# Optimization experiments

Hardware: AMD Instinct MI355X
Metric: run time of the kernel (lower is better)

Reference implementation:

```python
"""Two layers of a hybrid parallel-branch backbone for a diffusion / flow-matching generator.

Inputs:
  x      (BATCH, SEQ, D_MODEL)      noisy latent tokens on a flattened grid of width GRID_W
  c      (BATCH, D_MODEL)           per-sample conditioning vector (timestep + pooled condition)
  ctx    (BATCH, CTX_LEN, D_MODEL)  context tokens, an un-noised prefix sharing the trunk weights
  c_ctx  (D_MODEL,)                 learned constant modulation vector for context tokens
  per-layer parameters stacked on a leading DEPTH axis.
Output:
  (BATCH, SEQ, D_MODEL) latent stream after DEPTH layers.

Each layer: adaLN(RMSNorm(.)) -> ONE combined input projection whose columns are split among
  A: differential attention (4 heads, QK-norm, 2-D axial rotary on latent tokens)
  B: FNet-style 2-D Fourier mixing per channel group (+ per-group linear map)
  C: gMLP spatial gating unit over 128-token chunks (bidirectional, per head group)
each branch times SiLU(gate path), projected to D_MODEL, merged by per-channel sigmoid gates
computed from the input, then ONE output projection and an adaLN-gated residual.
"""
import math
import jax, jax.numpy as jnp
from jax import lax

D_MODEL = 1024
BATCH = 2
SEQ = 8192
DEPTH = 2

CTX_LEN = 256
GRID_W = 64

A_HEADS = 4
A_QK_DIM = 64
A_V_DIM = 2 * A_QK_DIM
A_WIDTH = A_HEADS * A_V_DIM
B_GROUPS = 4
B_GROUP_DIM = 64
B_WIDTH = B_GROUPS * B_GROUP_DIM
C_GROUPS = 4
C_GROUP_DIM = 64
C_WIDTH = C_GROUPS * C_GROUP_DIM
CHUNK = 128

N_BRANCH = 3
Q_BLOCK = 128
ROPE_BASE = 10000.0
AXIS_DIM = A_QK_DIM // 2
EPS = 1e-6

OFF_Q = 0
OFF_K = OFF_Q + A_WIDTH
OFF_V = OFF_K + A_WIDTH
OFF_F = OFF_V + A_WIDTH
OFF_U = OFF_F + B_WIDTH
OFF_VC = OFF_U + C_WIDTH
OFF_GATE = OFF_VC + C_WIDTH
GATE_WIDTH = A_WIDTH + B_WIDTH + C_WIDTH
OFF_MERGE = OFF_GATE + GATE_WIDTH
IN_WIDTH = OFF_MERGE + N_BRANCH * D_MODEL


def rms_norm(x, g):
    xf = x.astype(jnp.float32)
    y = xf * lax.rsqrt(jnp.mean(xf * xf, axis=-1, keepdims=True) + EPS)
    return (y * g.astype(jnp.float32)).astype(x.dtype)


def axial_rope_tables(n_tok):
    n_rows = n_tok // GRID_W
    row = jnp.repeat(jnp.arange(n_rows), GRID_W).astype(jnp.float32)
    col = jnp.tile(jnp.arange(GRID_W), n_rows).astype(jnp.float32)
    freqs = ROPE_BASE ** (-jnp.arange(0, AXIS_DIM, 2, dtype=jnp.float32) / AXIS_DIM)
    ang_r = row[:, None] * freqs
    ang_c = col[:, None] * freqs
    ang = jnp.concatenate([ang_r, ang_r, ang_c, ang_c], axis=-1)
    return jnp.cos(ang), jnp.sin(ang)


def rotate_half_axial(x):
    xs = x.reshape(x.shape[:-1] + (2, 2, AXIS_DIM // 2))
    x1, x2 = xs[..., 0, :], xs[..., 1, :]
    return jnp.stack([-x2, x1], axis=-2).reshape(x.shape)


def apply_rope(t, cos, sin):
    cos = cos[None, :, None, None, :].astype(t.dtype)
    sin = sin[None, :, None, None, :].astype(t.dtype)
    return t * cos + rotate_half_axial(t) * sin


def diff_attend(q, k, v, lam):
    s = jnp.einsum('bqhcd,bkhcd->bhcqk', q, k).astype(jnp.float32) * (A_QK_DIM ** -0.5)
    a = jax.nn.softmax(s, axis=-1)
    w = a[:, :, 0] - lam * a[:, :, 1]
    return jnp.einsum('bhqk,bkhe->bqhe', w.astype(v.dtype), v)


def blocked_latent_attention(q, k, v, lam):
    b, n = q.shape[:2]
    qb = q.reshape(b, n // Q_BLOCK, Q_BLOCK, A_HEADS, 2, A_QK_DIM).swapaxes(0, 1)
    ob = lax.map(lambda blk: diff_attend(blk, k, v, lam), qb)
    return ob.swapaxes(0, 1).reshape(b, n, A_HEADS, A_V_DIM)


def fourier_mix(f, w_f, b_f):
    b, n, _ = f.shape
    fg = f.reshape(b, n, B_GROUPS, B_GROUP_DIM).astype(jnp.float32)
    fr = jnp.fft.fft2(fg, axes=(1, 3), norm="ortho").real.astype(f.dtype)
    y = jnp.einsum('bngc,gcd->bngd', fr, w_f) + b_f
    return y.reshape(b, n, B_WIDTH)


def chunk_sgu(u, vc, ln_g, ln_b, w_s, b_s):
    b, n, _ = vc.shape
    vf = vc.astype(jnp.float32)
    mu = jnp.mean(vf, axis=-1, keepdims=True)
    var = jnp.mean(jnp.square(vf - mu), axis=-1, keepdims=True)
    vn = ((vf - mu) * lax.rsqrt(var + EPS) * ln_g.astype(jnp.float32)
          + ln_b.astype(jnp.float32)).astype(vc.dtype)
    vn = vn.reshape(b, n // CHUNK, CHUNK, C_GROUPS, C_GROUP_DIM)
    s = jnp.einsum('gpq,bnqgc->bnpgc', w_s, vn) + b_s.T[:, :, None]
    return u * s.reshape(b, n, C_WIDTH)


def merge_branches(p, o_a, w_f, b_f, ln_g, ln_b, w_s, b_s, w_br_a, w_br_b, w_br_c, w_out):
    o_b = fourier_mix(p[..., OFF_F:OFF_U], w_f, b_f)
    o_c = chunk_sgu(p[..., OFF_U:OFF_VC], p[..., OFF_VC:OFF_GATE], ln_g, ln_b, w_s, b_s)
    gate = jax.nn.silu(p[..., OFF_GATE:OFF_MERGE])
    ya = (o_a * gate[..., :A_WIDTH]) @ w_br_a
    yb = (o_b * gate[..., A_WIDTH:A_WIDTH + B_WIDTH]) @ w_br_b
    yc = (o_c * gate[..., A_WIDTH + B_WIDTH:]) @ w_br_c
    m = jax.nn.sigmoid(p[..., OFF_MERGE:])
    y = (m[..., :D_MODEL] * ya + m[..., D_MODEL:2 * D_MODEL] * yb
         + m[..., 2 * D_MODEL:] * yc)
    return y @ w_out


def setup_inputs(seed: int = 0) -> dict:
    key = jax.random.key(seed)
    ks = jax.random.split(key, 28)
    L, D = DEPTH, D_MODEL

    def nrm(k, shape, scale):
        return jax.random.normal(k, shape, jnp.float32) * scale

    return {
        "x": nrm(ks[0], (BATCH, SEQ, D), 1.0),
        "c": nrm(ks[1], (BATCH, D), 1.0),
        "ctx": nrm(ks[2], (BATCH, CTX_LEN, D), 1.0),
        "c_ctx": nrm(ks[3], (D,), 1.0),
        "w_ada": nrm(ks[4], (L, D, 3 * D), 0.5 * D ** -0.5),
        "b_ada": nrm(ks[5], (L, 3 * D), 0.02),
        "g_norm": 1.0 + nrm(ks[6], (L, D), 0.02),
        "w_in": nrm(ks[7], (L, D, IN_WIDTH), D ** -0.5),
        "g_q": 1.0 + nrm(ks[8], (L, A_QK_DIM), 0.02),
        "g_k": 1.0 + nrm(ks[9], (L, A_QK_DIM), 0.02),
        "lam_q1": nrm(ks[10], (L, A_QK_DIM), 0.1),
        "lam_k1": nrm(ks[11], (L, A_QK_DIM), 0.1),
        "lam_q2": nrm(ks[12], (L, A_QK_DIM), 0.1),
        "lam_k2": nrm(ks[13], (L, A_QK_DIM), 0.1),
        "g_sub": 1.0 + nrm(ks[14], (L, A_V_DIM), 0.02),
        "w_f": nrm(ks[15], (L, B_GROUPS, B_GROUP_DIM, B_GROUP_DIM), B_GROUP_DIM ** -0.5),
        "b_f": nrm(ks[16], (L, B_GROUPS, B_GROUP_DIM), 0.02),
        "ln_g": 1.0 + nrm(ks[17], (L, C_WIDTH), 0.02),
        "ln_b": nrm(ks[18], (L, C_WIDTH), 0.02),
        "w_s": nrm(ks[19], (L, C_GROUPS, CHUNK, CHUNK), CHUNK ** -0.5),
        "b_s": 1.0 + nrm(ks[20], (L, C_GROUPS, CHUNK), 0.02),
        "w_br_a": nrm(ks[21], (L, A_WIDTH, D), A_WIDTH ** -0.5),
        "w_br_b": nrm(ks[22], (L, B_WIDTH, D), B_WIDTH ** -0.5),
        "w_br_c": nrm(ks[23], (L, C_WIDTH, D), C_WIDTH ** -0.5),
        "w_out": nrm(ks[24], (L, D, D), D ** -0.5),
    }


def reference(x, c, ctx, c_ctx, w_ada, b_ada, g_norm, w_in, g_q, g_k,
              lam_q1, lam_k1, lam_q2, lam_k2, g_sub, w_f, b_f, ln_g, ln_b,
              w_s, b_s, w_br_a, w_br_b, w_br_c, w_out):
    b, n, _ = x.shape
    n_ctx = ctx.shape[1]
    cos, sin = axial_rope_tables(n)
    for l in range(DEPTH):
        last = l == DEPTH - 1
        lam_init = 0.8 - 0.6 * math.exp(-0.3 * l)
        lam = (jnp.exp(jnp.sum(lam_q1[l].astype(jnp.float32) * lam_k1[l].astype(jnp.float32)))
               - jnp.exp(jnp.sum(lam_q2[l].astype(jnp.float32) * lam_k2[l].astype(jnp.float32)))
               + lam_init)

        shift, scale, gate = jnp.split(jax.nn.silu(c) @ w_ada[l] + b_ada[l], 3, axis=-1)
        shift_c, scale_c, gate_c = jnp.split(jax.nn.silu(c_ctx) @ w_ada[l] + b_ada[l], 3, axis=-1)
        h = rms_norm(x, g_norm[l]) * (1.0 + scale[:, None, :]) + shift[:, None, :]
        h_ctx = rms_norm(ctx, g_norm[l]) * (1.0 + scale_c) + shift_c

        if last:
            kv_ctx = h_ctx @ w_in[l][:, OFF_K:OFF_F]
        else:
            p_ctx = h_ctx @ w_in[l]
            kv_ctx = p_ctx[..., OFF_K:OFF_F]
        k_ctx = rms_norm(kv_ctx[..., :A_WIDTH].reshape(b, n_ctx, A_HEADS, 2, A_QK_DIM), g_k[l])
        v_ctx = kv_ctx[..., A_WIDTH:].reshape(b, n_ctx, A_HEADS, A_V_DIM)

        p = h @ w_in[l]
        q = apply_rope(rms_norm(p[..., OFF_Q:OFF_K].reshape(b, n, A_HEADS, 2, A_QK_DIM), g_q[l]), cos, sin)
        k = apply_rope(rms_norm(p[..., OFF_K:OFF_V].reshape(b, n, A_HEADS, 2, A_QK_DIM), g_k[l]), cos, sin)
        v = p[..., OFF_V:OFF_F].reshape(b, n, A_HEADS, A_V_DIM)
        k_all = jnp.concatenate([k, k_ctx], axis=1)
        v_all = jnp.concatenate([v, v_ctx], axis=1)
        o_a = blocked_latent_attention(q, k_all, v_all, lam)
        o_a = (rms_norm(o_a, g_sub[l]) * (1.0 - lam_init)).reshape(b, n, A_WIDTH)
        out = merge_branches(p, o_a, w_f[l], b_f[l], ln_g[l], ln_b[l], w_s[l], b_s[l],
                             w_br_a[l], w_br_b[l], w_br_c[l], w_out[l])

        if not last:
            q_c = rms_norm(p_ctx[..., OFF_Q:OFF_K].reshape(b, n_ctx, A_HEADS, 2, A_QK_DIM), g_q[l])
            o_ac = diff_attend(q_c, k_ctx, v_ctx, lam)
            o_ac = (rms_norm(o_ac, g_sub[l]) * (1.0 - lam_init)).reshape(b, n_ctx, A_WIDTH)
            out_c = merge_branches(p_ctx, o_ac, w_f[l], b_f[l], ln_g[l], ln_b[l], w_s[l], b_s[l],
                                   w_br_a[l], w_br_b[l], w_br_c[l], w_out[l])
            ctx = ctx + gate_c * out_c

        x = x + gate[:, None, :] * out
    return x
```

## Files before the change

kernel.hip:

```cpp
#include <hip/hip_runtime.h>
#include <cstdio>
#include <cstdint>

#ifndef MK_N_LAUNCHES
#define MK_N_LAUNCHES 1
#endif

#define LAS __attribute__((address_space(3)))
#define GAS __attribute__((address_space(1)))
typedef unsigned short bf16_t;
typedef short bf16x8 __attribute__((ext_vector_type(8)));
typedef short s16x4 __attribute__((ext_vector_type(4)));
typedef float f32x4 __attribute__((ext_vector_type(4)));
typedef float f32x2 __attribute__((ext_vector_type(2)));
typedef float f32x16 __attribute__((ext_vector_type(16)));
typedef unsigned u32x4 __attribute__((ext_vector_type(4)));
typedef unsigned u32x2 __attribute__((ext_vector_type(2)));

constexpr int DM = 1024, BATCH = 2, SEQ = 8192, NCTX = 256, DEPTH = 2;
constexpr int MLAT = BATCH * SEQ, MCTX = BATCH * NCTX, MT = MLAT + MCTX;
constexpr int NKEY = SEQ + NCTX, NKT = NKEY / 64;
constexpr int INW = 6400;
constexpr int OFF_Q = 0, OFF_K = 512, OFF_V = 1024, OFF_F = 1536, OFF_U = 1792, OFF_VC = 2048, OFF_GATE = 2304, OFF_MERGE = 3328;
constexpr int NPHYS = 6656;
constexpr float EPS = 1e-6f;
constexpr float QSCALE = 0.125f * 1.4426950408889634f;

constexpr size_t KiB = 1024, MiB = 1u << 20;
constexpr size_t WS_CTL = 0, CTL_ZERO_BYTES = 64 * KiB;
constexpr size_t WS_MODP = 1 * MiB;
constexpr size_t WS_MODF = WS_MODP + 2304 * KiB;
constexpr size_t WS_ROPE = WS_MODF + 72 * KiB;
constexpr size_t WS_TW = WS_ROPE + 16 * KiB;
constexpr size_t WS_LAM = WS_TW + 64 * KiB;
constexpr size_t WS_C128 = WS_LAM + 1 * KiB;
constexpr size_t WS_S128 = WS_C128 + 32 * KiB;
constexpr size_t WS_T64 = WS_S128 + 32 * KiB;
constexpr size_t WS_TC256 = WS_T64 + 16 * KiB;
constexpr size_t WS_WSIMG = WS_TC256 + 256 * KiB;
constexpr size_t WS_SMALL_END = WS_WSIMG + 256 * KiB;
static_assert(WS_SMALL_END <= 5 * MiB, "small tables");
constexpr size_t WS_WIN = 5 * MiB;
constexpr size_t WS_WBR = 31 * MiB;
constexpr size_t WS_WOUT = 35 * MiB;
constexpr size_t WS_CTX1 = 39 * MiB;
constexpr size_t WS_H = 41 * MiB;
constexpr size_t WS_A = 74 * MiB;
constexpr size_t WS_R = 107 * MiB;
constexpr size_t SZ_QG = (size_t)MT * 512 * 2, SZ_KIMG = (size_t)BATCH * 4 * NKT * 16384, SZ_Z2 = (size_t)MT * 512 * 2, SZ_UG = (size_t)MT * 256 * 2, SZ_GS = (size_t)MT * 768 * 2;
constexpr size_t WS_QG = WS_R, WS_KIMG = WS_QG + SZ_QG, WS_VIMG = WS_KIMG + SZ_KIMG, WS_Z2 = WS_VIMG + SZ_KIMG, WS_UG = WS_Z2 + SZ_Z2, WS_VC = WS_UG + SZ_UG, WS_GS = WS_VC + SZ_UG;
constexpr size_t WS_MS = WS_R;
constexpr size_t WS_END = WS_GS + SZ_GS;
static_assert(WS_R + (size_t)MT * 3072 * 2 <= 256 * MiB && WS_END <= 256 * MiB, "d_ws map");

__device__ __forceinline__ unsigned f2bf(float f) { unsigned u = __builtin_bit_cast(unsigned, f); return (u + 0x7fffu + ((u >> 16) & 1u)) >> 16; }
__device__ __forceinline__ unsigned pk2(float lo, float hi) { return f2bf(lo) | (f2bf(hi) << 16); }
__device__ __forceinline__ unsigned cvt_pk_bf16(float lo, float hi) { unsigned r; asm volatile("v_cvt_pk_bf16_f32 %0, %1, %2" : "=v"(r) : "v"(lo), "v"(hi)); return r; }
__device__ __forceinline__ float bf2f(unsigned short v) { return __builtin_bit_cast(float, (unsigned)v << 16); }
__device__ __forceinline__ float bflo(unsigned w) { return __builtin_bit_cast(float, w << 16); }
__device__ __forceinline__ float bfhi(unsigned w) { return __builtin_bit_cast(float, w & 0xffff0000u); }
__device__ __forceinline__ float fast_sigmoid(float x) { return __builtin_amdgcn_rcpf(1.0f + __builtin_amdgcn_exp2f(-1.4426950408889634f * x)); }
__device__ __forceinline__ float fast_silu(float x) { return x * fast_sigmoid(x); }
__device__ __forceinline__ int crow(int r, int hi) { return (r & 3) + 8 * (r >> 2) + 4 * hi; }
__host__ __device__ __forceinline__ int perm32(int rho) { const int n = rho >> 4, i = rho & 15; return 8 * (i >> 2) + 4 * n + (i & 3); }
__host__ __device__ __forceinline__ int invperm32(int c) { return 16 * ((c >> 2) & 1) + 4 * (c >> 3) + (c & 3); }
#define LDS_WAIT() asm volatile("s_waitcnt lgkmcnt(0)" ::: "memory")
#define VM_WAIT() asm volatile("s_waitcnt vmcnt(0)" ::: "memory")

namespace pg8 {
constexpr int BM = 256, BK = 64, HALF = 128, HTB = HALF * BK * 2  , STAGE_BYTES = 8 * HTB;
__host__ __device__ __forceinline__ int lds_byte(int r, int c) { const int st = (r >> 4) * 2 + (c >> 5), rr = r & 15, cc = c & 31, ob = rr * 64 + cc * 2; return st * 1024 + (ob ^ (((ob >> 9) & 1) << 5)); }
__host__ __device__ __forceinline__ void stage_rc(int b, int& R, int& C) { const int st = b / 1024, sb = b % 1024, swz = sb ^ (((sb >> 9) & 1) << 5); R = (st >> 1) * 16 + swz / 64; C = (st & 1) * 32 + (swz % 64) / 2; }

struct Unit { int pm, pn, seg; };
struct Gemm { const bf16_t* A; const bf16_t* Bt; int lda, ldb; int k0_0, k0_1, k0_2; int nt_0, nt_1, nt_2; };

template <class Epi, class Sched, bool ALIGN_EPI = false, bool SP2 = false>
__device__ __forceinline__ void gemm_phase(LAS unsigned char* lds, const Gemm g, const Sched& S, const Epi& E, const int tid) {
    const int wid = __builtin_amdgcn_readfirstlane(tid >> 6), lane = tid & 63, wr = wid >> 2, wc = wid & 3, fr = lane & 15, fq = lane >> 4;
    unsigned voffA[2], voffB[2];
#pragma unroll
    for (int i = 0; i < 2; ++i) { int R, C; stage_rc(tid * 16 + i * 8192, R, C); voffA[i] = (unsigned)(R * g.lda + C) * 2u; voffB[i] = (unsigned)(R * g.ldb + C) * 2u; }
    const size_t kstep = (size_t)(BK * 2);
    const size_t hstepA = (size_t)HALF * g.lda * 2, hstepB = (size_t)HALF * g.ldb * 2;
    const size_t tstepA = 2 * hstepA, tstepB = 2 * hstepB;
    const unsigned ldsw = (unsigned)wid * 1024u;
    const int aoff = lds_byte(wr * 64 + fr, fq * 8), boff = lds_byte(wc * 32 + fr, fq * 8);
#define PG8_SA(b, h) (((b) * 2 + (h)) * HTB)
#define PG8_SB(b, h) ((4 + (b) * 2 + (h)) * HTB)
#define PG8_STAGE(bufoff, gbase, voff) do { _Pragma("unroll") for (int _i = 0; _i < 2; ++_i) \
        __builtin_amdgcn_global_load_lds((const unsigned*)((const char*)(gbase) + (voff)[_i]), (LAS unsigned*)(lds + (bufoff) + ldsw + _i * 8192), 16, 0, 0); } while (0)
#define PG8_LDA(dst, b, h) do { _Pragma("unroll") for (int m = 0; m < 4; ++m) _Pragma("unroll") for (int k = 0; k < 2; ++k) dst[m][k] = *(const LAS bf16x8*)(lds + PG8_SA(b, h) + aoff + m * 2048 + k * 1024); } while (0)
#define PG8_LDB(dst, b, h) do { _Pragma("unroll") for (int n = 0; n < 2; ++n) _Pragma("unroll") for (int k = 0; k < 2; ++k) dst[n][k] = *(const LAS bf16x8*)(lds + PG8_SB(b, h) + boff + n * 2048 + k * 1024); } while (0)
#define PG8_MMA(ai, bj, At, Bt) do { __builtin_amdgcn_s_setprio(1); _Pragma("unroll") for (int m = 0; m < 4; ++m) _Pragma("unroll") for (int n = 0; n < 2; ++n) _Pragma("unroll") for (int k = 0; k < 2; ++k) \
        acc[ai][bj][m][n] = __builtin_amdgcn_mfma_f32_16x16x32_bf16(Bt[n][k], At[m][k], acc[ai][bj][m][n], 0, 0, 0); __builtin_amdgcn_s_setprio(0); } while (0)
#define PG8_WAIT_V(n) asm volatile("s_waitcnt vmcnt(" #n ")" ::: "memory")
#define PG8_WAIT_L(n) asm volatile("s_waitcnt lgkmcnt(" #n ")" ::: "memory")
#define PG8_BAR __builtin_amdgcn_s_barrier()
#define PG8_SCHED __builtin_amdgcn_sched_barrier(0)
#define PG8_K0(u) ((u).seg == 0 ? g.k0_0 : ((u).seg == 1 ? g.k0_1 : g.k0_2))
#define PG8_NT(u) ((u).seg == 0 ? g.nt_0 : ((u).seg == 1 ? g.nt_1 : g.nt_2))
#define PG8_UA(u) ((const char*)g.A + (size_t)(u).pm * tstepA + (size_t)PG8_K0(u) * 2)
#define PG8_UB(u) ((const char*)g.Bt + (size_t)(u).pn * tstepB + (size_t)PG8_K0(u) * 2)
    Unit cur, nxt; int ui = 0;
    if (!S.next(0, cur)) return;
    f32x4 acc[2][2][4][2];
#pragma unroll
    for (int a = 0; a < 2; ++a)
#pragma unroll
        for (int b = 0; b < 2; ++b)
#pragma unroll
            for (int m = 0; m < 4; ++m)
#pragma unroll
                for (int n = 0; n < 2; ++n) acc[a][b][m][n] = (f32x4){0.f, 0.f, 0.f, 0.f};
    bf16x8 At[4][2], B0[2][2], B1[2][2];
    const char* cA = PG8_UA(cur); const char* cB = PG8_UB(cur); int nt = PG8_NT(cur);
    if constexpr (SP2) {
        PG8_STAGE(PG8_SB(0, 0), cB, voffB); PG8_STAGE(PG8_SB(0, 1), cB + hstepB, voffB); PG8_STAGE(PG8_SA(0, 0), cA, voffA); PG8_STAGE(PG8_SA(0, 1), cA + hstepA, voffA);
        if (wr == 1) PG8_BAR;
        PG8_WAIT_V(2); PG8_BAR;
        PG8_STAGE(PG8_SB(1, 0), cB + kstep, voffB); PG8_STAGE(PG8_SA(1, 0), cA + kstep, voffA); PG8_STAGE(PG8_SB(1, 1), cB + hstepB + kstep, voffB);
        PG8_WAIT_V(6); PG8_BAR;
    } else {
        PG8_STAGE(PG8_SB(0, 0), cB, voffB); PG8_STAGE(PG8_SA(0, 0), cA, voffA); PG8_STAGE(PG8_SB(0, 1), cB + hstepB, voffB); PG8_STAGE(PG8_SA(0, 1), cA + hstepA, voffA);
        if (wr == 1) PG8_BAR;
        PG8_WAIT_V(4); PG8_BAR;
        PG8_STAGE(PG8_SB(1, 0), cB + kstep, voffB); PG8_STAGE(PG8_SA(1, 0), cA + kstep, voffA); PG8_STAGE(PG8_SB(1, 1), cB + hstepB + kstep, voffB);
        PG8_WAIT_V(6); PG8_BAR;
    }
    for (;;) {
        const bool has_next = S.next(ui + 1, nxt);
        const char* nA = has_next ? PG8_UA(nxt) : cA; const char* nB = has_next ? PG8_UB(nxt) : cB;
        for (int t = 0; t < nt; t += 2) {
            const bool last = (t == nt - 2);
            const char* a1 = cA + (size_t)(t + 1) * kstep;
            const char* a2 = last ? nA : cA + (size_t)(t + 2) * kstep; const char* b2 = last ? nB : cB + (size_t)(t + 2) * kstep;
            const char* a3 = a2 + kstep; const char* b3 = b2 + kstep;
            if constexpr (SP2) {
            PG8_LDB(B0, 0, 0); PG8_LDB(B1, 0, 1); PG8_SCHED; PG8_LDA(At, 0, 0); PG8_STAGE(PG8_SA(1, 1), a1 + hstepA, voffA);
            PG8_WAIT_V(8); PG8_WAIT_L(0); PG8_BAR; PG8_MMA(0, 0, At, B0); PG8_MMA(0, 1, At, B1); PG8_BAR; PG8_SCHED;
            PG8_LDA(At, 0, 1); PG8_STAGE(PG8_SB(0, 0), b2, voffB); PG8_STAGE(PG8_SB(0, 1), b2 + hstepB, voffB); PG8_STAGE(PG8_SA(0, 0), a2, voffA);
            PG8_WAIT_V(8); PG8_WAIT_L(0); PG8_BAR; PG8_MMA(1, 0, At, B0); PG8_MMA(1, 1, At, B1); PG8_BAR; PG8_SCHED;
            PG8_LDB(B0, 1, 0); PG8_LDB(B1, 1, 1); PG8_SCHED; PG8_LDA(At, 1, 0); PG8_STAGE(PG8_SA(0, 1), a2 + hstepA, voffA);
            PG8_WAIT_V(8); PG8_WAIT_L(0); PG8_BAR; PG8_MMA(0, 0, At, B0); PG8_MMA(0, 1, At, B1); PG8_BAR; PG8_SCHED;
            PG8_LDA(At, 1, 1); PG8_STAGE(PG8_SB(1, 0), b3, voffB); PG8_STAGE(PG8_SB(1, 1), b3 + hstepB, voffB); PG8_STAGE(PG8_SA(1, 0), a3, voffA);
            PG8_WAIT_V(8); PG8_WAIT_L(0); PG8_BAR; PG8_MMA(1, 0, At, B0); PG8_MMA(1, 1, At, B1); PG8_BAR; PG8_SCHED;
            } else {
            PG8_LDB(B0, 0, 0); PG8_SCHED; PG8_LDA(At, 0, 0); PG8_STAGE(PG8_SA(1, 1), a1 + hstepA, voffA);
            PG8_WAIT_L(8); PG8_BAR; PG8_WAIT_L(0); PG8_MMA(0, 0, At, B0); PG8_BAR; PG8_SCHED;
            PG8_LDB(B1, 0, 1); PG8_STAGE(PG8_SB(0, 0), b2, voffB);
            PG8_BAR; PG8_WAIT_L(0); PG8_MMA(0, 1, At, B1); PG8_BAR;
            PG8_LDA(At, 0, 1); PG8_STAGE(PG8_SA(0, 0), a2, voffA);
            PG8_BAR; PG8_WAIT_L(0); PG8_MMA(1, 0, At, B0); PG8_BAR; PG8_SCHED;
            PG8_STAGE(PG8_SB(0, 1), b2 + hstepB, voffB);
            PG8_WAIT_V(6); PG8_BAR; PG8_MMA(1, 1, At, B1); PG8_BAR;
            PG8_LDB(B0, 1, 0); PG8_SCHED; PG8_LDA(At, 1, 0); PG8_STAGE(PG8_SA(0, 1), a2 + hstepA, voffA);
            PG8_WAIT_L(8); PG8_BAR; PG8_WAIT_L(0); PG8_MMA(0, 0, At, B0); PG8_BAR; PG8_SCHED;
            PG8_LDB(B1, 1, 1); PG8_STAGE(PG8_SB(1, 0), b3, voffB);
            PG8_BAR; PG8_WAIT_L(0); PG8_MMA(0, 1, At, B1); PG8_BAR;
            PG8_LDA(At, 1, 1); PG8_STAGE(PG8_SA(1, 0), a3, voffA);
            PG8_BAR; PG8_WAIT_L(0); PG8_MMA(1, 0, At, B0); PG8_BAR; PG8_SCHED;
            PG8_STAGE(PG8_SB(1, 1), b3 + hstepB, voffB);
            PG8_WAIT_V(6); PG8_BAR; PG8_MMA(1, 1, At, B1); PG8_BAR;
            }
        }
        if constexpr (ALIGN_EPI) { if (wr == 0) PG8_BAR; }
        E(acc, cur, wr, wc, fr, fq);
        if (!has_next) break;
#pragma unroll
        for (int a = 0; a < 2; ++a)
#pragma unroll
            for (int b = 0; b < 2; ++b)
#pragma unroll
                for (int m = 0; m < 4; ++m)
#pragma unroll
                    for (int n = 0; n < 2; ++n) acc[a][b][m][n] = (f32x4){0.f, 0.f, 0.f, 0.f};
        cur = nxt; cA = nA; cB = nB; nt = PG8_NT(cur); ++ui;
        if constexpr (ALIGN_EPI) { if (wr == 1) PG8_BAR; }
    }
    PG8_WAIT_V(0);
    if constexpr (!ALIGN_EPI) { if (wr == 0) PG8_BAR; }
    PG8_BAR;
#undef PG8_SA
#undef PG8_SB
#undef PG8_STAGE
#undef PG8_LDA
#undef PG8_LDB
#undef PG8_MMA
#undef PG8_WAIT_V
#undef PG8_WAIT_L
#undef PG8_BAR
#undef PG8_SCHED
#undef PG8_K0
#undef PG8_NT
#undef PG8_UA
#undef PG8_UB
}
}

#define XB_TMO      128
#define XB_XCNT(j)  (256  + 64 * (j))
#define XB_XSUB(j)  (1280 + 64 * (j))
#define XB_XGEN(j)  (2304 + 64 * (j))
#define XB_TOP      3328
#define XB_TOPGEN   3392
#define XCD_BAR_WORDS 3456
#define XB_SPIN_CAP (1u << 18)
__device__ __forceinline__ unsigned xb_ld(unsigned* p)              { return __hip_atomic_load(p, __ATOMIC_RELAXED, __HIP_MEMORY_SCOPE_AGENT); }
__device__ __forceinline__ unsigned xb_add(unsigned* p, unsigned v) { return __hip_atomic_fetch_add(p, v, __ATOMIC_RELAXED, __HIP_MEMORY_SCOPE_AGENT); }
__device__ __forceinline__ unsigned xb_xcc_id() { return (unsigned)__builtin_amdgcn_s_getreg((3 << 11) | 20) & 0xFu; }
#define XB_SPIN(cond, bar) do { unsigned _sp = 0; while (cond) { __builtin_amdgcn_s_sleep(1); \
    if ((++_sp & 255u) == 0u) { if (xb_ld(&(bar)[XB_TMO])) break; if (_sp > XB_SPIN_CAP) { atomicAdd(&(bar)[XB_TMO], 1u); break; } } } } while (0)
struct XcdBarrier { unsigned* bar; unsigned x; volatile LAS unsigned* st; };
__device__ __forceinline__ XcdBarrier xcd_barrier_post(unsigned* bar, volatile LAS unsigned* st) {
    XcdBarrier b; b.bar = bar; b.x = xb_xcc_id(); b.st = st;
    if (threadIdx.x == 0) (void)xb_add(&bar[XB_XCNT(b.x)], 1u);
    return b;
}
__device__ __forceinline__ void xcd_barrier_complete(unsigned* bar, unsigned x, unsigned& nloc, unsigned& nx) {
    const unsigned G = gridDim.x * gridDim.y * gridDim.z;
    unsigned sum, cnt, mine, sp = 0u;
    for (;;) {
        sum = 0u; cnt = 0u; mine = 0u;
#pragma unroll
        for (unsigned j = 0; j < 16; ++j) { const unsigned c = xb_ld(&bar[XB_XCNT(j)]); sum += c; cnt += (c > 0u) ? 1u : 0u; mine = (j == x) ? c : mine; }
        if (sum == G) break;
        __builtin_amdgcn_s_sleep(1);
        if ((++sp & 255u) == 0u) { if (xb_ld(&bar[XB_TMO])) break; if (sp > XB_SPIN_CAP) { atomicAdd(&bar[XB_TMO], 1u); break; } }
    }
    nloc = mine > 0u ? mine : 1u; nx = cnt > 0u ? cnt : 1u;
}
__device__ __forceinline__ void xcd_barrier(const XcdBarrier& b) {
    asm volatile("s_waitcnt vmcnt(0)" ::: "memory");
    __syncthreads();
    if (threadIdx.x == 0) {
        unsigned* bar = b.bar;
        __builtin_amdgcn_s_waitcnt(0);
        unsigned nloc = b.st[0], nx = b.st[1];
        if (nloc == 0u) { xcd_barrier_complete(bar, b.x, nloc, nx); b.st[0] = nloc; b.st[1] = nx; }
        const unsigned old = xb_add(&bar[XB_XSUB(b.x)], 1u);
        const unsigned gen = old / nloc;
        if (old + 1u == (gen + 1u) * nloc) {
            __builtin_amdgcn_fence(__ATOMIC_RELEASE, "agent");
            asm volatile("s_waitcnt vmcnt(0)" ::: "memory");
            const unsigned og = xb_add(&bar[XB_TOP], 1u);
            const unsigned tg = og / nx;
            if (og + 1u == (tg + 1u) * nx) xb_add(&bar[XB_TOPGEN], 1u);
            else XB_SPIN(xb_ld(&bar[XB_TOPGEN]) == tg, bar);
            __builtin_amdgcn_fence(__ATOMIC_ACQUIRE, "agent");
            xb_add(&bar[XB_XGEN(b.x)], 1u);
            asm volatile("s_waitcnt vmcnt(0)" ::: "memory");
        } else {
            XB_SPIN(xb_ld(&bar[XB_XGEN(b.x)]) == gen, bar);
            __builtin_amdgcn_fence(__ATOMIC_ACQUIRE, "agent");
            asm volatile("s_waitcnt vmcnt(0)" ::: "memory");
        }
    }
    __syncthreads();
}

constexpr int NWAVES = 8, NTHREADS = 512, GRID = 256;
constexpr int LDS_BYTES = 147456;
constexpr int MISC_OFF = 131072 + 320;
constexpr int CW_BAR = 4096;

struct Args {
    const float* in[25];
    float* out; unsigned char* ws;
    int ph_lo, ph_hi;
};

struct Frame {
    LAS unsigned char* lds;
    int tid, lane, wave, vcu;
    const float* const* in;
    float* out; unsigned char* ws;
};
enum { I_X = 0, I_C, I_CTX, I_CCTX, I_WADA, I_BADA, I_GNORM, I_WIN, I_GQ, I_GK, I_LQ1, I_LK1, I_LQ2, I_LK2, I_GSUB, I_WF, I_BF, I_LNG, I_LNB, I_WS, I_BS, I_WBRA, I_WBRB, I_WBRC, I_WOUT };

__device__ __forceinline__ void transpose_item(const float* W, int ldw, int k0, int lcol0, bool perm, bf16_t* dst, int ldd, int prow0, int dcol0, LAS float* scr, int lane) {
#pragma unroll 8
    for (int i = 0; i < 32; ++i) { const int kk = 2 * i + (lane >> 5); scr[kk * 33 + (lane & 31)] = W[(size_t)(k0 + kk) * ldw + lcol0 + (lane & 31)]; }
    LDS_WAIT(); asm volatile("" ::: "memory");
    const int c = lane & 7;
#pragma unroll
    for (int j = 0; j < 4; ++j) { const int n = (lane >> 3) + 8 * j; const int jn = perm ? perm32(n) : n; const LAS float* s = scr + (8 * c) * 33 + jn;
        u32x4 o; o.x = pk2(s[0 * 33], s[1 * 33]); o.y = pk2(s[2 * 33], s[3 * 33]); o.z = pk2(s[4 * 33], s[5 * 33]); o.w = pk2(s[6 * 33], s[7 * 33]);
        *(GAS u32x4*)(dst + (size_t)(prow0 + n) * ldd + dcol0 + k0 + 8 * c) = o; }
    LDS_WAIT(); asm volatile("" ::: "memory");
}
__device__ __forceinline__ bool win_block_map(int pb, int& lcol, bool& perm) {
    const int tile = pb >> 3, w = pb & 7, bj = w >> 2, wc = w & 3;
    if (tile < 2) { lcol = OFF_Q + (4 * (tile & 1) + wc) * 64 + 32 * bj; perm = false; return true; }
    if (tile < 4) { lcol = OFF_K + (4 * (tile & 1) + wc) * 64 + 32 * bj; perm = false; return true; }
    perm = true;
    if (tile < 6) { lcol = OFF_V + 256 * (tile - 4) + 32 * w; return true; }
    if (tile < 8) return false;
    if (tile < 10) { lcol = (bj == 0 ? OFF_U : OFF_GATE + 768) + 128 * (tile - 8) + 32 * wc; return true; }
    if (tile == 10) { lcol = OFF_VC + 32 * w; return true; }
    if (tile < 14) { lcol = OFF_GATE + 256 * (tile - 11) + 32 * w; return true; }
    lcol = OFF_MERGE + 256 * (tile - 14) + 32 * w; return true;
}
__device__ __forceinline__ float cos2pi(int a, int n) { return cospif(2.0f * (float)a / (float)n); }
__device__ __forceinline__ float sin2pi(int a, int n) { return sinpif(2.0f * (float)a / (float)n); }

__device__ __forceinline__ void ph0_prologue(const Args& a, LAS unsigned char* lds, int tid, int lane, int wave, int vcu) {
    unsigned char* ws = a.ws;
    const int gw = vcu * NWAVES + wave, NGW = GRID * NWAVES;
    const int gt = vcu * NTHREADS + tid, NGT = GRID * NTHREADS;
    {
        LAS float* scr = (LAS float*)(lds + wave * 16384);
        constexpr int I_WIN_N = DEPTH * 208 * 16;
        constexpr int I_BR_N = DEPTH * 32 * 16;
        constexpr int I_OUT_N = DEPTH * 32 * 16;
        for (int it = gw; it < I_WIN_N + I_BR_N + I_OUT_N; it += NGW) {
            int r = it;
            if (r < I_WIN_N) {
                const int l = r / (208 * 16), q = r % (208 * 16), pb = q >> 4, kb = q & 15; int lcol; bool perm;
                if (!win_block_map(pb, lcol, perm)) continue;
                transpose_item(a.in[I_WIN] + (size_t)l * DM * INW, INW, 64 * kb, lcol, perm, (bf16_t*)(ws + WS_WIN) + (size_t)l * NPHYS * DM, DM, 32 * pb, 0, scr, lane);
                continue;
            }
            r -= I_WIN_N;
            if (r < I_BR_N) {
                const int l = r / 512, q = r % 512, pb = q >> 4, kb = q & 15;
                const float* W; int ksrc;
                if (kb < 8) { W = a.in[I_WBRA] + (size_t)l * 512 * DM; ksrc = 64 * kb; } else if (kb < 12) { W = a.in[I_WBRB] + (size_t)l * 256 * DM; ksrc = 64 * (kb - 8); } else { W = a.in[I_WBRC] + (size_t)l * 256 * DM; ksrc = 64 * (kb - 12); }
                transpose_item(W, DM, ksrc, 32 * pb, true, (bf16_t*)(ws + WS_WBR) + (size_t)l * DM * DM, DM, 32 * pb, 64 * kb - ksrc, scr, lane);
                continue;
            }
            r -= I_BR_N;
            { const int l = r / 512, q = r % 512, pb = q >> 4, kb = q & 15;
              transpose_item(a.in[I_WOUT] + (size_t)l * DM * DM, DM, 64 * kb, 32 * pb, false, (bf16_t*)(ws + WS_WOUT) + (size_t)l * DM * DM, DM, 32 * pb, 0, scr, lane); }
        }
    }
    __syncthreads();
    {
        LAS float* Wb = (LAS float*)lds;
        LAS float* Tt = Wb + 64 * 65;
        LAS float* Wf = Tt + 64 * 2 * 65;
        LAS float* tc = Wf + 64 * 65;
        for (int it = vcu; it < DEPTH * 4 * 16; it += GRID) {
            const int l = it / 64, g = (it >> 4) & 3, kb = it & 15;
            const float* win = a.in[I_WIN] + (size_t)l * DM * INW; const float* wf = a.in[I_WF] + (size_t)(l * 4 + g) * 64 * 64;
            for (int e = tid; e < 4096; e += NTHREADS) { const int r = e >> 6, c = e & 63; Wb[r * 65 + c] = win[(size_t)(64 * kb + r) * INW + OFF_F + 64 * g + c]; Wf[r * 65 + c] = wf[r * 64 + c]; }
            if (tid < 64) { tc[tid] = cos2pi(tid, 64); tc[64 + tid] = sin2pi(tid, 64); }
            __syncthreads();
            for (int e = tid; e < 64 * 128; e += NTHREADS) { const int k = e >> 7, ri = (e >> 6) & 1, cp = e & 63; float s = 0.f;
                for (int c = 0; c < 64; ++c) s += Wb[k * 65 + c] * tc[ri * 64 + ((c * cp) & 63)];
                Tt[(k * 2 + ri) * 65 + cp] = ri ? -s : s; }
            __syncthreads();
            bf16_t* dst = (bf16_t*)(ws + WS_WIN) + (size_t)l * NPHYS * DM;
            for (int e = tid; e < 128 * 64; e += NTHREADS) { const int k = e & 63, rd = e >> 6, ri = rd >> 6, d = rd & 63; float s = 0.f;
                for (int cp = 0; cp < 64; ++cp) s += Tt[(k * 2 + ri) * 65 + cp] * Wf[cp * 65 + d];
                const int ch = 64 * g + d, prow = 6 * 256 + ri * 256 + (ch & ~31) + invperm32(ch & 31);
                dst[(size_t)prow * DM + 64 * kb + k] = (bf16_t)f2bf(s); }
            __syncthreads();
        }
    }
    {
        float* ropec = (float*)(ws + WS_ROPE); float* ropes = ropec + 2048;
        for (int e = gt; e < 2048; e += NGT) { const int pos = e >> 4, f = e & 15; const float freq = powf(10000.0f, -(float)(2 * f) / 32.0f); const float ang = (float)pos * freq; ropec[e] = cosf(ang); ropes[e] = sinf(ang); }
        f32x2* tw = (f32x2*)(ws + WS_TW);
        for (int e = gt; e < 8192; e += NGT) tw[e] = (f32x2){cos2pi(e, 8192), sin2pi(e, 8192)};
        bf16_t* c128 = (bf16_t*)(ws + WS_C128); bf16_t* s128 = (bf16_t*)(ws + WS_S128);
        for (int e = gt; e < 4 * 8 * 64 * 8; e += NGT) { const int j = e & 7, ln = (e >> 3) & 63, s = (e >> 9) & 7, mb = e >> 12; const int row = 32 * mb + (ln & 31), k = 16 * s + 8 * (j >> 2) + 4 * (ln >> 5) + (j & 3);
            const int ph = (row * k) & 127; c128[e] = (bf16_t)f2bf(cos2pi(ph, 128)); s128[e] = (bf16_t)f2bf(sin2pi(ph, 128)); }
        bf16_t* t64 = (bf16_t*)(ws + WS_T64);
        for (int e = gt; e < 2 * 8 * 64 * 8; e += NGT) { const int j = e & 7, ln = (e >> 3) & 63, s = (e >> 9) & 7, mb = e >> 12; const int row = 32 * mb + (ln & 31), k = 16 * s + 8 * (j >> 2) + 4 * (ln >> 5) + (j & 3);
            const int ri = k >> 6, c = k & 63, ph = (row * c) & 63; t64[e] = (bf16_t)f2bf(ri ? sin2pi(ph, 64) : cos2pi(ph, 64)); }
        bf16_t* tc256 = (bf16_t*)(ws + WS_TC256);
        for (int e = gt; e < 8 * 32 * 64 * 8; e += NGT) { const int j = e & 7, ln = (e >> 3) & 63, s = (e >> 9) & 31, mb = e >> 14; const int row = 32 * mb + (ln & 31), k = 16 * s + 8 * (j >> 2) + 4 * (ln >> 5) + (j & 3);
            const int ri = k >> 8, n = k & 255, ph = (row * n) & 255; tc256[e] = (bf16_t)f2bf(ri ? sin2pi(ph, 256) : cos2pi(ph, 256)); }
        bf16_t* wsimg = (bf16_t*)(ws + WS_WSIMG);
        for (int e = gt; e < DEPTH * 4 * 4 * 8 * 64 * 8; e += NGT) { const int j = e & 7, ln = (e >> 3) & 63, s = (e >> 9) & 7, mb = (e >> 12) & 3, lg = e >> 14; const int row = 32 * mb + (ln & 31), k = 16 * s + 8 * (j >> 2) + 4 * (ln >> 5) + (j & 3);
            wsimg[e] = (bf16_t)f2bf(a.in[I_WS][(size_t)lg * 128 * 128 + row * 128 + k]); }
        if (gt < DEPTH) { const int l = gt; float s1 = 0.f, s2 = 0.f;
            for (int i = 0; i < 64; ++i) { s1 += a.in[I_LQ1][l * 64 + i] * a.in[I_LK1][l * 64 + i]; s2 += a.in[I_LQ2][l * 64 + i] * a.in[I_LK2][l * 64 + i]; }
            const float lam_init = 0.8f - 0.6f * expf(-0.3f * (float)l);
            float* lam = (float*)(ws + WS_LAM); lam[2 * l] = expf(s1) - expf(s2) + lam_init; lam[2 * l + 1] = 1.0f - lam_init; }
    }
    {
        float* part = (float*)(ws + WS_MODP);
        for (int it = gw; it < DEPTH * 12 * 32; it += NGW) {
            const int l = it / 384, q = it % 384, cc = q >> 5, kc = q & 31; const int col = 256 * cc + 4 * lane;
            const float* w = a.in[I_WADA] + (size_t)l * DM * 3072 + col;
            f32x4 s0 = {0.f, 0.f, 0.f, 0.f}, s1 = s0, s2 = s0;
#pragma unroll 8
            for (int kk = 0; kk < 32; ++kk) { const int k = 32 * kc + kk; const f32x4 wv = *(const f32x4*)(w + (size_t)k * 3072);
                const float a0 = fast_silu(a.in[I_C][k]), a1 = fast_silu(a.in[I_C][DM + k]), a2 = fast_silu(a.in[I_CCTX][k]);
                s0 += wv * a0; s1 += wv * a1; s2 += wv * a2; }
            float* p = part + ((size_t)(l * 32 + kc) * 3) * 3072 + col;
            *(f32x4*)(p) = s0; *(f32x4*)(p + 3072) = s1; *(f32x4*)(p + 2 * 3072) = s2;
        }
    }
}

__device__ __forceinline__ void prepass(const Args& a, int l, LAS unsigned char* lds, int tid, int lane, int wave, int vcu) {
    unsigned char* ws = a.ws;
    const float* part = (const float*)(ws + WS_MODP); float* modf = (float*)(ws + WS_MODF);
    if (l == 0) {
        if (tid < 72) { const int o = vcu * 72 + tid; const int ll = o / 9216, rj = o % 9216, r = rj / 3072, j = rj % 3072; float s = a.in[I_BADA][ll * 3072 + j];
#pragma unroll 4
            for (int kc = 0; kc < 32; ++kc) s += part[((size_t)(ll * 32 + kc) * 3 + r) * 3072 + j];
            modf[o] = s; }
    }
    const int row0 = vcu * 66, row1 = row0 + 66;
    LAS float* coef = (LAS float*)lds;
    for (int r = 0; r < 3; ++r) {
        const int lo = r == 0 ? 0 : (r == 1 ? SEQ : MLAT), hi = r == 0 ? SEQ : (r == 1 ? MLAT : MT);
        if (row1 <= lo || row0 >= hi) continue;
        for (int k = tid; k < DM; k += NTHREADS) {
            float sh, sc;
            if (l == 0) { sh = a.in[I_BADA][k]; sc = a.in[I_BADA][DM + k];
#pragma unroll 4
                for (int kc = 0; kc < 32; ++kc) { const float* p = part + ((size_t)(kc) * 3 + r) * 3072; sh += p[k]; sc += p[DM + k]; } }
            else { sh = modf[(size_t)(l * 3 + r) * 3072 + k]; sc = modf[(size_t)(l * 3 + r) * 3072 + DM + k]; }
            coef[(r * 2) * DM + k] = a.in[I_GNORM][l * DM + k] * (1.0f + sc); coef[(r * 2 + 1) * DM + k] = sh;
        }
    }
    __syncthreads();
    const float* xlat = l == 0 ? a.in[I_X] : a.out; const float* xctx = l == 0 ? a.in[I_CTX] : (const float*)(ws + WS_CTX1);
    bf16_t* H = (bf16_t*)(ws + WS_H);
    for (int m = row0 + wave; m < row1; m += NWAVES) {
        const int r = m < SEQ ? 0 : (m < MLAT ? 1 : 2);
        const float* xrow = m < MLAT ? xlat + (size_t)m * DM : xctx + (size_t)(m - MLAT) * DM;
        const GAS f32x4* xr = (const GAS f32x4*)xrow + lane;
        f32x4 v[4]; float s2 = 0.f;
#pragma unroll
        for (int j = 0; j < 4; ++j) { v[j] = xr[64 * j]; s2 += (v[j].x * v[j].x + v[j].y * v[j].y) + (v[j].z * v[j].z + v[j].w * v[j].w); }
#pragma unroll
        for (int o = 1; o < 64; o <<= 1) s2 += __shfl_xor(s2, o);
        const float rstd = rsqrtf(s2 * (1.0f / DM) + EPS);
        GAS u32x2* o8 = (GAS u32x2*)(H + (size_t)m * DM) + lane;
#pragma unroll
        for (int j = 0; j < 4; ++j) { const f32x4 ga = *(const LAS f32x4*)(coef + (r * 2) * DM + 256 * j + 4 * lane), sh = *(const LAS f32x4*)(coef + (r * 2 + 1) * DM + 256 * j + 4 * lane);
            const f32x4 h = v[j] * rstd * ga + sh; u32x2 w; w.x = pk2(h.x, h.y); w.y = pk2(h.z, h.w); o8[64 * j] = w; }
    }
    __syncthreads();
}

struct TileSched {
    int x, c, pn0, npn, nseg, nctx, cpn0, cnpn;
    __device__ __forceinline__ bool next(int i, pg8::Unit& u) const {
        const int ti = i / nseg; u.seg = i - ti * nseg;
        const int j = ti * 32 + c;
        if (j < 8 * npn) { u.pm = 8 * x + (j & 7); u.pn = pn0 + (j >> 3); return true; }
        const int id = (j - 8 * npn) * 8 + x;
        if (id < nctx) { u.pm = 64 + (id & 1); u.pn = cpn0 + (id >> 1); return true; }
        return false;
    }
};

struct EpiIn {
    unsigned char* ws; const float* gq; const float* gk; const float* ropec; const float* ropes;
    __device__ __forceinline__ void operator()(const f32x4 (&acc)[2][2][4][2], const pg8::Unit& u, int wr, int wc, int fr, int fq) const {
        const bool ctx = u.pm >= 64; const int b = ctx ? u.pm - 64 : (u.pm >> 5);
        const int rbase = u.pm * 256 + wr * 64 + fr;
        const int pn = u.pn;
        if (pn < 4) {
            const bool isK = pn >= 2; const int gi = 4 * (pn & 1) + wc, h = gi >> 1, comp = gi & 1;
            const float* gsrc = isK ? gk : gq;
            f32x4 gv[2][2];
#pragma unroll
            for (int bj = 0; bj < 2; ++bj)
#pragma unroll
                for (int n = 0; n < 2; ++n) gv[bj][n] = *(const f32x4*)(gsrc + 32 * bj + 16 * n + 4 * fq);
#pragma unroll
            for (int ai = 0; ai < 2; ++ai)
#pragma unroll
                for (int m = 0; m < 4; ++m) {
                    const int row = rbase + ai * 128 + m * 16;
                    f32x4 v[2][2]; float ss = 0.f;
#pragma unroll
                    for (int bj = 0; bj < 2; ++bj)
#pragma unroll
                        for (int n = 0; n < 2; ++n) { v[bj][n] = acc[ai][bj][m][n]; ss += (v[bj][n].x * v[bj][n].x + v[bj][n].y * v[bj][n].y) + (v[bj][n].z * v[bj][n].z + v[bj][n].w * v[bj][n].w); }
                    ss += __shfl_xor(ss, 16); ss += __shfl_xor(ss, 32);
                    const float rstd = rsqrtf(ss * (1.0f / 64.0f) + EPS);
#pragma unroll
                    for (int bj = 0; bj < 2; ++bj)
#pragma unroll
                        for (int n = 0; n < 2; ++n) v[bj][n] = v[bj][n] * rstd * gv[bj][n];
                    int kx;
                    if (!ctx) { const int ntok = row - b * SEQ; kx = ntok;
#pragma unroll
                        for (int bj = 0; bj < 2; ++bj) { const int pos = bj == 0 ? (ntok >> 6) : (ntok & 63);
                            const f32x4 c4 = *(const f32x4*)(ropec + pos * 16 + 4 * fq), s4 = *(const f32x4*)(ropes + pos * 16 + 4 * fq);
                            const f32x4 x1 = v[bj][0], x2 = v[bj][1]; v[bj][0] = x1 * c4 - x2 * s4; v[bj][1] = x2 * c4 + x1 * s4; } }
                    else kx = SEQ + (row - MLAT - b * NCTX);
#pragma unroll
                    for (int bj = 0; bj < 2; ++bj) {
                        f32x4 p0 = v[bj][0], p1 = v[bj][1];
                        if (!isK) { p0 = p0 * QSCALE; p1 = p1 * QSCALE; }
                        u32x4 w; w.x = cvt_pk_bf16(p0.x, p0.y); w.y = cvt_pk_bf16(p0.z, p0.w); w.z = cvt_pk_bf16(p1.x, p1.y); w.w = cvt_pk_bf16(p1.z, p1.w);
                        if (!isK) *(u32x4*)((bf16_t*)(ws + WS_QG) + ((size_t)row * 4 + h) * 128 + comp * 64 + (bj * 4 + fq) * 8) = w;
                        else *(u32x4*)(ws + WS_KIMG + ((size_t)((b * 4 + h) * NKT + (kx >> 6)) * 16 + comp * 8 + bj * 4 + fq) * 1024 + (kx & 63) * 16) = w;
                    }
                }
            return;
        }
#pragma unroll
        for (int ai = 0; ai < 2; ++ai)
#pragma unroll
            for (int m = 0; m < 4; ++m) {
                const int row = rbase + ai * 128 + m * 16;
                if (pn == 8 || pn == 9) {
                    f32x4 p0, p1;
#pragma unroll
                    for (int e = 0; e < 4; ++e) { p0[e] = acc[ai][0][m][0][e] * fast_silu(acc[ai][1][m][0][e]); p1[e] = acc[ai][0][m][1][e] * fast_silu(acc[ai][1][m][1][e]); }
                    u32x4 w; w.x = cvt_pk_bf16(p0.x, p0.y); w.y = cvt_pk_bf16(p0.z, p0.w); w.z = cvt_pk_bf16(p1.x, p1.y); w.w = cvt_pk_bf16(p1.z, p1.w);
                    *(u32x4*)((bf16_t*)(ws + WS_UG) + (size_t)row * 256 + 128 * (pn - 8) + 32 * wc + 8 * fq) = w;
                    continue;
                }
#pragma unroll
                for (int bj = 0; bj < 2; ++bj) {
                    f32x4 p0 = acc[ai][bj][m][0], p1 = acc[ai][bj][m][1];
                    const int lc = 128 * bj + 32 * wc + 8 * fq;
                    unsigned char* dst;
                    if (pn < 6) { const int kx = ctx ? SEQ + (row - MLAT - b * NCTX) : row - b * SEQ; const int h = 2 * (pn - 4) + bj;
                        dst = ws + WS_VIMG + ((size_t)((b * 4 + h) * NKT + (kx >> 6)) * 16 + wc * 4 + ((kx & 63) >> 4)) * 1024 + (kx & 15) * 64 + fq * 16; }
                    else if (pn < 8) dst = ws + WS_Z2 + ((size_t)row * 512 + 256 * (pn - 6) + lc) * 2;
                    else if (pn == 10) dst = ws + WS_VC + ((size_t)row * 256 + lc) * 2;
                    else if (pn < 14) {
#pragma unroll
                        for (int e = 0; e < 4; ++e) { p0[e] = fast_silu(p0[e]); p1[e] = fast_silu(p1[e]); }
                        dst = ws + WS_GS + ((size_t)row * 768 + 256 * (pn - 11) + lc) * 2; }
                    else {
#pragma unroll
                        for (int e = 0; e < 4; ++e) { p0[e] = fast_sigmoid(p0[e]); p1[e] = fast_sigmoid(p1[e]); }
                        dst = ws + WS_MS + ((size_t)row * 3072 + 256 * (pn - 14) + lc) * 2; }
                    u32x4 w; w.x = cvt_pk_bf16(p0.x, p0.y); w.y = cvt_pk_bf16(p0.z, p0.w); w.z = cvt_pk_bf16(p1.x, p1.y); w.w = cvt_pk_bf16(p1.z, p1.w);
                    *(u32x4*)dst = w;
                }
            }
    }
};

struct EpiY {
    const bf16_t* MS; bf16_t* Y;
    __device__ __forceinline__ void operator()(const f32x4 (&acc)[2][2][4][2], const pg8::Unit& u, int wr, int wc, int fr, int fq) const {
        const int rbase = u.pm * 256 + wr * 64 + fr;
#pragma unroll
        for (int ai = 0; ai < 2; ++ai)
#pragma unroll
            for (int m = 0; m < 4; ++m) {
                const int row = rbase + ai * 128 + m * 16;
#pragma unroll
                for (int bj = 0; bj < 2; ++bj) {
                    const int col = 256 * u.pn + 128 * bj + 32 * wc + 8 * fq;
                    const u32x4 mg = *(const u32x4*)(MS + (size_t)row * 3072 + u.seg * 1024 + col);
                    f32x4 p0 = acc[ai][bj][m][0], p1 = acc[ai][bj][m][1];
                    p0.x *= bflo(mg.x); p0.y *= bfhi(mg.x); p0.z *= bflo(mg.y); p0.w *= bfhi(mg.y); p1.x *= bflo(mg.z); p1.y *= bfhi(mg.z); p1.z *= bflo(mg.w); p1.w *= bfhi(mg.w);
                    bf16_t* yp = Y + (size_t)row * DM + col;
                    if (u.seg != 0) { const u32x4 yo = *(const u32x4*)yp;
                        p0.x += bflo(yo.x); p0.y += bfhi(yo.x); p0.z += bflo(yo.y); p0.w += bfhi(yo.y); p1.x += bflo(yo.z); p1.y += bfhi(yo.z); p1.z += bflo(yo.w); p1.w += bfhi(yo.w); }
                    u32x4 w; w.x = cvt_pk_bf16(p0.x, p0.y); w.y = cvt_pk_bf16(p0.z, p0.w); w.z = cvt_pk_bf16(p1.x, p1.y); w.w = cvt_pk_bf16(p1.z, p1.w);
                    *(u32x4*)yp = w;
                }
            }
    }
};

struct EpiOut {
    const float* xlat; float* olat; const float* xctx; float* octx; const float* gate;
    __device__ __forceinline__ void operator()(const f32x4 (&acc)[2][2][4][2], const pg8::Unit& u, int wr, int wc, int fr, int fq) const {
        const bool ctx = u.pm >= 64; const int r = ctx ? 2 : (u.pm >> 5);
        const int rbase = u.pm * 256 + wr * 64 + fr;
        const float* src = ctx ? xctx - (size_t)MLAT * DM : xlat; float* dst = ctx ? octx - (size_t)MLAT * DM : olat;
#pragma unroll
        for (int bj = 0; bj < 2; ++bj)
#pragma unroll
            for (int n = 0; n < 2; ++n) {
                const int col = 256 * u.pn + 128 * bj + 32 * wc + 16 * n + 4 * fq;
                const f32x4 gv = *(const f32x4*)(gate + (size_t)r * 3072 + col);
#pragma unroll
                for (int ai = 0; ai < 2; ++ai)
#pragma unroll
                    for (int m = 0; m < 4; ++m) { const size_t off = (size_t)(rbase + ai * 128 + m * 16) * DM + col;
                        const f32x4 xo = *(const f32x4*)(src + off); *(f32x4*)(dst + off) = xo + gv * acc[ai][bj][m][n]; }
            }
    }
};

typedef short v4i16_t __attribute__((ext_vector_type(4)));
__device__ __forceinline__ s16x4 vtr(LAS const unsigned char* p) { return __builtin_bit_cast(s16x4, __builtin_amdgcn_ds_read_tr16_b64_v4i16((LAS v4i16_t*)p)); }
__device__ __forceinline__ int tr_lane_off(int lane) { return ((lane >> 4) & 1) * 32 + (lane & 3) * 8 + (4 * (lane >> 5) + ((lane & 15) >> 2)) * 64; }
__device__ __forceinline__ bf16x8 bfrag(LAS const unsigned char* piece_plus_laneoff) {
    const s16x4 lo = vtr(piece_plus_laneoff), hi = vtr(piece_plus_laneoff + 512);
    return (bf16x8){lo[0], lo[1], lo[2], lo[3], hi[0], hi[1], hi[2], hi[3]};
}
template <class RP> __device__ __forceinline__ void stage_pieces(LAS unsigned char* dst, int nrows, int ncols, RP rp, int tid) {
    const int cpr = ncols >> 3, total = nrows * cpr, pcs = ncols >> 5;
    for (int c = tid; c < total; c += NTHREADS) { const int row = c / cpr, cc = c - row * cpr;
        const u32x4 v = *(const u32x4*)(rp(row) + cc * 8);
        *(LAS u32x4*)(dst + ((row >> 4) * pcs + (cc >> 2)) * 1024 + (row & 15) * 64 + (cc & 3) * 16) = v; }
}
#define MFMA32(a, b, c) __builtin_amdgcn_mfma_f32_32x32x16_bf16(a, b, c, 0, 0, 0)
__device__ __forceinline__ bf16x8 afrag_img(const bf16_t* img, int KS, int mb, int s, int lane) { return *(const bf16x8*)(img + ((size_t)(mb * KS + s) * 64 + lane) * 8); }

__device__ __forceinline__ void f1_unit(unsigned char* ws, LAS unsigned char* lds, int unit, int tid, int lane, int wave) {
    const int b = unit >> 7, c = (unit >> 1) & 63, chh = unit & 1;
    bf16_t* Z2 = (bf16_t*)(ws + WS_Z2);
    const bf16_t* base = Z2 + ((size_t)(b * SEQ + c)) * 512 + chh * 128;
    stage_pieces(lds, 128, 128, [&](int r) { return base + (size_t)r * 64 * 512; }, tid);
    stage_pieces(lds + 32768, 128, 128, [&](int r) { return base + (size_t)r * 64 * 512 + 256; }, tid);
    __syncthreads();
    const int mb = wave & 3, cbp = wave >> 2, hi = lane >> 5, r32 = lane & 31, lo = tr_lane_off(lane);
    const bf16_t* c128 = (const bf16_t*)(ws + WS_C128); const bf16_t* s128 = (const bf16_t*)(ws + WS_S128);
    f32x16 outr[2], t1[2], t2[2];
#pragma unroll
    for (int e = 0; e < 2; ++e) { outr[e] = f32x16{}; t1[e] = f32x16{}; t2[e] = f32x16{}; }
#pragma unroll 1
    for (int s = 0; s < 8; ++s) {
        const bf16x8 cf = afrag_img(c128, 8, mb, s, lane), sf = afrag_img(s128, 8, mb, s, lane);
#pragma unroll
        for (int e = 0; e < 2; ++e) {
            const bf16x8 xr = bfrag(lds + (s * 4 + 2 * cbp + e) * 1024 + lo), xi = bfrag(lds + 32768 + (s * 4 + 2 * cbp + e) * 1024 + lo);
            outr[e] = MFMA32(cf, xr, outr[e]); outr[e] = MFMA32(sf, xi, outr[e]); t1[e] = MFMA32(cf, xi, t1[e]); t2[e] = MFMA32(sf, xr, t2[e]);
        }
    }
    const f32x2* tw = (const f32x2*)(ws + WS_TW);
#pragma unroll
    for (int e = 0; e < 2; ++e)
#pragma unroll
        for (int r = 0; r < 16; ++r) {
            const int k1 = 32 * mb + crow(r, hi), ch = chh * 128 + 32 * (2 * cbp + e) + r32;
            const float yr = outr[e][r], yi = t1[e][r] - t2[e][r];
            const f32x2 t = tw[(c * k1) & 8191];
            bf16_t* o = Z2 + ((size_t)(b * SEQ + 64 * k1 + c)) * 512 + ch;
            o[0] = (bf16_t)f2bf(yr * t.x + yi * t.y); o[256] = (bf16_t)f2bf(yi * t.x - yr * t.y);
            if ((r & 3) == 3) __builtin_amdgcn_sched_barrier(0);
        }
    __syncthreads();
}

__device__ __forceinline__ void sgu_unit(const Args& a, int l, LAS unsigned char* lds, int cu, int tid, int lane, int wave) {
    unsigned char* ws = a.ws;
    const int row0 = cu < 128 ? cu * 128 : MLAT + (cu - 128) * 128;
    const bf16_t* VC = (const bf16_t*)(ws + WS_VC);
    {
        const int tok = tid >> 2, qt = tid & 3;
        const u32x4* src = (const u32x4*)(VC + (size_t)(row0 + tok) * 256 + qt * 64);
        u32x4 raw[8]; float s = 0.f;
#pragma unroll
        for (int i = 0; i < 8; ++i) { raw[i] = src[i]; s += (bflo(raw[i].x) + bfhi(raw[i].x)) + (bflo(raw[i].y) + bfhi(raw[i].y)) + (bflo(raw[i].z) + bfhi(raw[i].z)) + (bflo(raw[i].w) + bfhi(raw[i].w)); }
        s += __shfl_xor(s, 1); s += __shfl_xor(s, 2);
        const float mu = s * (1.0f / 256.0f); float q = 0.f;
#pragma unroll
        for (int i = 0; i < 8; ++i) {
#pragma unroll
            for (int e = 0; e < 4; ++e) { const float d0 = bflo(raw[i][e]) - mu, d1 = bfhi(raw[i][e]) - mu; q += d0 * d0 + d1 * d1; } }
        q += __shfl_xor(q, 1); q += __shfl_xor(q, 2);
        const float rstd = rsqrtf(q * (1.0f / 256.0f) + EPS);
        const float* lg = a.in[I_LNG] + l * 256 + qt * 64; const float* lb = a.in[I_LNB] + l * 256 + qt * 64;
#pragma unroll
        for (int i = 0; i < 8; ++i) { u32x4 w;
#pragma unroll
            for (int e = 0; e < 4; ++e) { const int ch = 8 * i + 2 * e; w[e] = pk2((bflo(raw[i][e]) - mu) * rstd * lg[ch] + lb[ch], (bfhi(raw[i][e]) - mu) * rstd * lg[ch + 1] + lb[ch + 1]); }
            const int cc = qt * 8 + i;
            *(LAS u32x4*)(lds + ((tok >> 4) * 8 + (cc >> 2)) * 1024 + (tok & 15) * 64 + (cc & 3) * 16) = w; __builtin_amdgcn_sched_barrier(0); }
    }
    __syncthreads();
    const int g = wave >> 1, ph = wave & 1, hi = lane >> 5, r32 = lane & 31, lo = tr_lane_off(lane);
    const bf16_t* img = (const bf16_t*)(ws + WS_WSIMG) + (size_t)(l * 4 + g) * 16384;
    f32x16 acc[2][2];
#pragma unroll
    for (int i = 0; i < 2; ++i) { acc[i][0] = f32x16{}; acc[i][1] = f32x16{}; }
#pragma unroll 1
    for (int s = 0; s < 8; ++s) {
        const bf16x8 a0 = afrag_img(img, 8, 2 * ph, s, lane), a1 = afrag_img(img, 8, 2 * ph + 1, s, lane);
        const bf16x8 b0 = bfrag(lds + (s * 8 + 2 * g) * 1024 + lo), b1 = bfrag(lds + (s * 8 + 2 * g + 1) * 1024 + lo);
        acc[0][0] = MFMA32(a0, b0, acc[0][0]); acc[0][1] = MFMA32(a0, b1, acc[0][1]); acc[1][0] = MFMA32(a1, b0, acc[1][0]); acc[1][1] = MFMA32(a1, b1, acc[1][1]);
    }
    const bf16_t* UG = (const bf16_t*)(ws + WS_UG); bf16_t* A = (bf16_t*)(ws + WS_A);
    const float* bs = a.in[I_BS] + (size_t)(l * 4 + g) * 128;
#pragma unroll
    for (int i = 0; i < 2; ++i)
#pragma unroll
        for (int e = 0; e < 2; ++e)
#pragma unroll
            for (int r = 0; r < 16; ++r) { const int p = 32 * (2 * ph + i) + crow(r, hi), ch = 64 * g + 32 * e + r32;
                const float sv = acc[i][e][r] + bs[p]; const float ug = bf2f(UG[(size_t)(row0 + p) * 256 + ch]);
                A[(size_t)(row0 + p) * DM + 768 + ch] = (bf16_t)f2bf(ug * sv); if ((r & 3) == 3) __builtin_amdgcn_sched_barrier(0); }
    __syncthreads();
}

__device__ __forceinline__ void ctxf_unit(const Args& a, int l, LAS unsigned char* lds, int unit, int tid, int lane, int wave) {
    unsigned char* ws = a.ws;
    const int b = unit >> 2, chq = unit & 3;
    const bf16_t* Z2 = (const bf16_t*)(ws + WS_Z2);
    stage_pieces(lds, 512, 64, [&](int k) { return Z2 + (size_t)(MLAT + b * NCTX + (k & 255)) * 512 + (k >> 8) * 256 + chq * 64; }, tid);
    __syncthreads();
    const int mb = wave, hi = lane >> 5, r32 = lane & 31, lo = tr_lane_off(lane);
    const bf16_t* img = (const bf16_t*)(ws + WS_TC256);
    f32x16 acc[2]; acc[0] = f32x16{}; acc[1] = f32x16{};
#pragma unroll 4
    for (int s = 0; s < 32; ++s) { const bf16x8 af = afrag_img(img, 32, mb, s, lane);
        acc[0] = MFMA32(af, bfrag(lds + (s * 2) * 1024 + lo), acc[0]); acc[1] = MFMA32(af, bfrag(lds + (s * 2 + 1) * 1024 + lo), acc[1]); }
    const bf16_t* GS = (const bf16_t*)(ws + WS_GS); bf16_t* A = (bf16_t*)(ws + WS_A);
#pragma unroll
    for (int e = 0; e < 2; ++e)
#pragma unroll
        for (int r = 0; r < 16; ++r) { const int np = 32 * mb + crow(r, hi), ch = 64 * chq + 32 * e + r32; const size_t row = MLAT + b * NCTX + np;
            const float v = acc[e][r] * (1.0f / 128.0f) + a.in[I_BF][l * 256 + ch];
            A[row * DM + 512 + ch] = (bf16_t)f2bf(v * bf2f(GS[row * 768 + 512 + ch])); if ((r & 3) == 3) __builtin_amdgcn_sched_barrier(0); }
    __syncthreads();
}

__device__ __forceinline__ void f2_unit(const Args& a, int l, LAS unsigned char* lds, int unit, int tid, int lane, int wave) {
    unsigned char* ws = a.ws;
    const int b = unit >> 7, k1 = unit & 127;
    const bf16_t* Z2 = (const bf16_t*)(ws + WS_Z2);
    stage_pieces(lds, 128, 256, [&](int k) { return Z2 + (size_t)(b * SEQ + 64 * k1 + (k & 63)) * 512 + (k >> 6) * 256; }, tid);
    __syncthreads();
    const int cb = wave, hi = lane >> 5, r32 = lane & 31, lo = tr_lane_off(lane);
    const bf16_t* img = (const bf16_t*)(ws + WS_T64);
    f32x16 acc[2]; acc[0] = f32x16{}; acc[1] = f32x16{};
#pragma unroll 4
    for (int s = 0; s < 8; ++s) { const bf16x8 bf = bfrag(lds + (s * 8 + cb) * 1024 + lo);
        acc[0] = MFMA32(afrag_img(img, 8, 0, s, lane), bf, acc[0]); acc[1] = MFMA32(afrag_img(img, 8, 1, s, lane), bf, acc[1]); }
    const bf16_t* GS = (const bf16_t*)(ws + WS_GS); bf16_t* A = (bf16_t*)(ws + WS_A);
    const float nrm = 0.0013810679320049757f;
#pragma unroll
    for (int mb = 0; mb < 2; ++mb)
#pragma unroll
        for (int r = 0; r < 16; ++r) { const int k2 = 32 * mb + crow(r, hi), ch = 32 * cb + r32; const size_t row = (size_t)b * SEQ + k1 + 128 * k2;
            const float v = acc[mb][r] * nrm + a.in[I_BF][l * 256 + ch];
            A[row * DM + 512 + ch] = (bf16_t)f2bf(v * bf2f(GS[row * 768 + 512 + ch])); if ((r & 3) == 3) __builtin_amdgcn_sched_barrier(0); }
    __syncthreads();
}

__device__ __forceinline__ void attn_unit(const Args& a, int l, LAS unsigned char* lds, int b, int h, int qrow0, int t0, int nt, int tid, int lane, int wave) {
    unsigned char* ws = a.ws;
    const int comp = wave >> 2, qg = wave & 3, hi = lane >> 5, r32 = lane & 31;
    const bf16_t* Qg = (const bf16_t*)(ws + WS_QG);
    const unsigned char* kimg = ws + WS_KIMG + (size_t)(b * 4 + h) * NKT * 16384;
    const unsigned char* vimg = ws + WS_VIMG + (size_t)(b * 4 + h) * NKT * 16384;
    bf16x8 qr[4];
    { const bf16_t* qp = Qg + ((size_t)(qrow0 + 32 * qg + r32) * 4 + h) * 128 + comp * 64 + 8 * hi;
#pragma unroll
      for (int d0 = 0; d0 < 4; ++d0) qr[d0] = *(const bf16x8*)(qp + 16 * d0); }
    f32x16 o[4];
#pragma unroll
    for (int d = 0; d < 4; ++d) o[d] = f32x16{};
    float lsum = 0.f;
    const int lo = tr_lane_off(lane);
#define ATT_DMA(t, buf) do { const unsigned char* ks_ = kimg + (size_t)(t) * 16384 + wave * 2048 + lane * 16; const unsigned char* vs_ = vimg + (size_t)(t) * 16384 + wave * 2048 + lane * 16; \
        LAS unsigned char* kd_ = lds + (buf) * 32768 + wave * 2048; \
        __builtin_amdgcn_global_load_lds((const unsigned*)ks_, (LAS unsigned*)kd_, 16, 0, 0); __builtin_amdgcn_global_load_lds((const unsigned*)(ks_ + 1024), (LAS unsigned*)(kd_ + 1024), 16, 0, 0); \
        __builtin_amdgcn_global_load_lds((const unsigned*)vs_, (LAS unsigned*)(kd_ + 16384), 16, 0, 0); __builtin_amdgcn_global_load_lds((const unsigned*)(vs_ + 1024), (LAS unsigned*)(kd_ + 16384 + 1024), 16, 0, 0); } while (0)
    ATT_DMA(t0, 0);
    VM_WAIT(); __syncthreads();
    for (int t = 0; t < nt; ++t) {
        const int buf = t & 1;
        if (t + 1 < nt) ATT_DMA(t0 + t + 1, buf ^ 1);
        LAS const unsigned char* kb = lds + buf * 32768 + comp * 8192 + hi * 1024 + r32 * 16;
        LAS const unsigned char* vb = lds + buf * 32768 + 16384 + lo;
        f32x16 c0 = f32x16{}, c1 = f32x16{};
#pragma unroll
        for (int d0 = 0; d0 < 4; ++d0) {
            const bf16x8 k0 = *(const LAS bf16x8*)(kb + d0 * 2048), k1 = *(const LAS bf16x8*)(kb + d0 * 2048 + 512);
            c0 = MFMA32(k0, qr[d0], c0); c1 = MFMA32(k1, qr[d0], c1);
        }
        float ps = 0.f;
#pragma unroll
        for (int r = 0; r < 16; ++r) { c0[r] = __builtin_amdgcn_exp2f(c0[r]); c1[r] = __builtin_amdgcn_exp2f(c1[r]); ps += c0[r] + c1[r]; }
        lsum += ps;
        u32x4 pw[4];
#pragma unroll
        for (int e = 0; e < 4; ++e) { pw[0][e] = cvt_pk_bf16(c0[2 * e], c0[2 * e + 1]); pw[1][e] = cvt_pk_bf16(c0[8 + 2 * e], c0[9 + 2 * e]); pw[2][e] = cvt_pk_bf16(c1[2 * e], c1[2 * e + 1]); pw[3][e] = cvt_pk_bf16(c1[8 + 2 * e], c1[9 + 2 * e]); }
#pragma unroll
        for (int d = 0; d < 4; ++d)
#pragma unroll
            for (int s = 0; s < 4; ++s) o[d] = MFMA32(__builtin_bit_cast(bf16x8, pw[s]), bfrag(vb + (d * 4 + s) * 1024), o[d]);
        VM_WAIT(); __syncthreads();
    }
#undef ATT_DMA
    LAS float* ost = (LAS float*)lds;
    LAS float* lw = (LAS float*)(lds + 72 * 1024);
    lsum += __shfl_xor(lsum, 32);
    if (hi == 0) lw[wave * 32 + r32] = lsum;
    LDS_WAIT(); asm volatile("" ::: "memory");
    const float* lamp = (const float*)(ws + WS_LAM) + 2 * l;
    const float lam = lamp[0], oscale = lamp[1];
    float rl[16];
#pragma unroll
    for (int r = 0; r < 16; ++r) rl[r] = __builtin_amdgcn_rcpf(lw[wave * 32 + crow(r, hi)]);
    if (comp == 0) {
#pragma unroll
        for (int d = 0; d < 4; ++d)
#pragma unroll
            for (int r = 0; r < 16; ++r) ost[(32 * qg + crow(r, hi)) * 132 + 32 * d + r32] = o[d][r] * rl[r];
    }
    __syncthreads();
    if (comp == 1) {
#pragma unroll
        for (int d = 0; d < 4; ++d)
#pragma unroll
            for (int r = 0; r < 16; ++r) ost[(32 * qg + crow(r, hi)) * 132 + 32 * d + r32] -= lam * o[d][r] * rl[r];
    }
    __syncthreads();
    {
        const int row = tid >> 2, qt = tid & 3; const LAS float* src = ost + row * 132 + 32 * qt;
        float v[32]; float ss = 0.f;
#pragma unroll
        for (int i = 0; i < 32; ++i) { v[i] = src[i]; ss += v[i] * v[i]; }
        ss += __shfl_xor(ss, 1); ss += __shfl_xor(ss, 2);
        const float rstd = rsqrtf(ss * (1.0f / 128.0f) + EPS) * oscale;
        const size_t grow = (size_t)qrow0 + row;
        const bf16_t* gs = (const bf16_t*)(ws + WS_GS) + grow * 768 + h * 128 + 32 * qt;
        bf16_t* dst = (bf16_t*)(ws + WS_A) + grow * DM + h * 128 + 32 * qt;
        const float* gsub = a.in[I_GSUB] + l * 128 + 32 * qt;
#pragma unroll
        for (int i = 0; i < 4; ++i) { const u32x4 gw = *(const u32x4*)(gs + 8 * i); u32x4 w;
#pragma unroll
            for (int e = 0; e < 4; ++e) { const int j = 8 * i + 2 * e; w[e] = pk2(v[j] * rstd * gsub[j] * bflo(gw[e]), v[j + 1] * rstd * gsub[j + 1] * bfhi(gw[e])); }
            *(u32x4*)(dst + 8 * i) = w; }
    }
    __syncthreads();
}

constexpr int N_PHASES = 15;
__global__ void __launch_bounds__(NTHREADS, 2) fwd_kernel(Args args) {
    extern __shared__ __attribute__((aligned(16))) unsigned char lds_raw[];
    LAS unsigned char* lds = (LAS unsigned char*)lds_raw;
    const int tid = threadIdx.x, lane = tid & 63, wave = __builtin_amdgcn_readfirstlane(tid >> 6);
    const int bx = blockIdx.x, vcu = (bx % 8) * (GRID / 8) + bx / 8;
    unsigned char* ws = args.ws;
    volatile LAS unsigned* MISC = (volatile LAS unsigned*)(lds + MISC_OFF);
    for (int u = tid; u < 32; u += NTHREADS) MISC[u] = 0u;
    __syncthreads();
    XcdBarrier bar; bar.bar = (unsigned*)(ws + WS_CTL) + CW_BAR; bar.x = 0; bar.st = nullptr;
    const bool one_launch = (args.ph_hi - args.ph_lo) > 1;
    if (one_launch) bar = xcd_barrier_post((unsigned*)(ws + WS_CTL) + CW_BAR, MISC + 8);
    const int lo = args.ph_lo, hi = args.ph_hi;
#ifndef PHMASK
#define PHMASK 0xffff
#endif
#define EN(b) (((PHMASK) >> (b)) & 1)
#define IN(k) (lo <= (k) && (k) < hi)
#define LAUNDER() int tid_ = tid, vcu_ = vcu; asm volatile("" : "+v"(tid_)); asm volatile("" : "+s"(vcu_)); const int lane_ = tid_ & 63, wave_ = __builtin_amdgcn_readfirstlane(tid_ >> 6); (void)lane_; (void)wave_
#define SEAM(k) do { if (IN(k) && IN((k) + 1)) { XcdBarrier b2_ = bar; asm volatile("" : "+s"(b2_.bar)); xcd_barrier(b2_); } } while (0)

    if (EN(0) && IN(0)) { LAUNDER(); ph0_prologue(args, lds, tid_, lane_, wave_, vcu_); SEAM(0); }
    if (EN(1) && IN(1)) { LAUNDER(); prepass(args, 0, lds, tid_, lane_, wave_, vcu_); SEAM(1); }
#pragma unroll 1
    for (int l = 0; l < DEPTH; ++l) {
        const int pb = l == 0 ? 2 : 9;
        const bf16_t* Wl = (const bf16_t*)(ws + WS_WIN) + (size_t)l * NPHYS * DM;
        if (EN(2) && IN(pb)) {
            LAUNDER();
            pg8::Gemm g{(const bf16_t*)(ws + WS_H), Wl, DM, DM, 0, 0, 0, 16, 16, 16};
            TileSched S{vcu_ >> 5, vcu_ & 31, 0, 14, 1, l == 0 ? 28 : 8, l == 0 ? 0 : 2, l == 0 ? 14 : 4};
            EpiIn E{ws, args.in[I_GQ] + l * 64, args.in[I_GK] + l * 64, (const float*)(ws + WS_ROPE), (const float*)(ws + WS_ROPE) + 2048};
            pg8::gemm_phase<EpiIn, TileSched, true, true>(lds, g, S, E, tid_);
            SEAM(pb);
        }
        if (EN(3) && IN(pb + 1)) {
            LAUNDER();
            if (EN(8)) f1_unit(ws, lds, vcu_, tid_, lane_, wave_);
            const int nsgu = l == 0 ? 132 : 128;
            if (EN(9)) for (int cu = vcu_; cu < nsgu; cu += GRID) sgu_unit(args, l, lds, cu, tid_, lane_, wave_);
            if (EN(10) && l == 0 && vcu_ >= 248) ctxf_unit(args, l, lds, vcu_ - 248, tid_, lane_, wave_);
            SEAM(pb + 1);
        }
        if (EN(4) && IN(pb + 2)) {
            LAUNDER();
            if (EN(11)) f2_unit(args, l, lds, vcu_, tid_, lane_, wave_);
            const int bh = vcu_ >> 5, qb = vcu_ & 31;
            if (EN(12)) {
                const int nun = (l == 0 && qb < 2) ? 3 : 2;
#pragma unroll 1
                for (int ui = 0; ui < nun; ++ui) {
                    const int qrow0 = ui < 2 ? (bh >> 2) * SEQ + 256 * qb + 128 * ui : MLAT + (bh >> 2) * NCTX + 128 * qb;
                    attn_unit(args, l, lds, bh >> 2, bh & 3, qrow0, ui < 2 ? 0 : SEQ / 64, ui < 2 ? NKT : NCTX / 64, tid_, lane_, wave_);
                }
            }
            SEAM(pb + 2);
        }
        if (EN(5) && IN(pb + 3)) {
            LAUNDER();
            pg8::Gemm g{(const bf16_t*)(ws + WS_H), Wl, DM, DM, 0, 0, 0, 16, 16, 16};
            TileSched S{vcu_ >> 5, vcu_ & 31, 14, 12, 1, l == 0 ? 24 : 0, 14, 12};
            EpiIn E{ws, nullptr, nullptr, nullptr, nullptr};
            pg8::gemm_phase<EpiIn, TileSched, true, true>(lds, g, S, E, tid_);
            SEAM(pb + 3);
        }
        if (EN(6) && IN(pb + 4)) {
            LAUNDER();
            pg8::Gemm g{(const bf16_t*)(ws + WS_A), (const bf16_t*)(ws + WS_WBR) + (size_t)l * DM * DM, DM, DM, 0, 512, 768, 8, 4, 4};
            TileSched S{vcu_ >> 5, vcu_ & 31, 0, 4, 3, l == 0 ? 8 : 0, 0, 4};
            EpiY E{(const bf16_t*)(ws + WS_MS), (bf16_t*)(ws + WS_H)};
            pg8::gemm_phase<EpiY, TileSched, true, true>(lds, g, S, E, tid_);
            SEAM(pb + 4);
        }
        if (EN(7) && IN(pb + 5)) {
            LAUNDER();
            pg8::Gemm g{(const bf16_t*)(ws + WS_H), (const bf16_t*)(ws + WS_WOUT) + (size_t)l * DM * DM, DM, DM, 0, 0, 0, 16, 16, 16};
            TileSched S{vcu_ >> 5, vcu_ & 31, 0, 4, 1, l == 0 ? 8 : 0, 0, 4};
            EpiOut E{l == 0 ? args.in[I_X] : args.out, args.out, args.in[I_CTX], (float*)(ws + WS_CTX1), (const float*)(ws + WS_MODF) + (size_t)(l * 3) * 3072 + 2048};
            pg8::gemm_phase<EpiOut, TileSched, true, true>(lds, g, S, E, tid_);
            SEAM(pb + 5);
        }
        if (EN(1) && l == 0 && IN(8)) { LAUNDER(); prepass(args, 1, lds, tid_, lane_, wave_, vcu_); SEAM(8); }
    }
#undef IN
#undef SEAM
}

extern "C" void kernel_launch(void* const* d_in, const int* in_sizes, int n_in, void* d_out, int out_size, void* d_ws, size_t ws_size, hipStream_t stream) {
    static int ready = 0;
    if (ready == 0) {
        if (n_in != 25 || out_size != MLAT * DM || ws_size < 256 * MiB) { fprintf(stderr, "kernel_launch: unexpected shapes (n_in %d out %d ws %zu)\n", n_in, out_size, ws_size); ready = -1; return; }
        int dev = 0, cus = 0, per_cu = 0;
        hipGetDevice(&dev); hipDeviceGetAttribute(&cus, hipDeviceAttributeMultiprocessorCount, dev);
        if (hipFuncSetAttribute((const void*)fwd_kernel, hipFuncAttributeMaxDynamicSharedMemorySize, LDS_BYTES) != hipSuccess) { fprintf(stderr, "kernel_launch: hipFuncSetAttribute failed\n"); ready = -1; return; }
        hipOccupancyMaxActiveBlocksPerMultiprocessor(&per_cu, (const void*)fwd_kernel, NTHREADS, LDS_BYTES);
        (void)hipGetLastError();
        if (cus != GRID || per_cu < 1) fprintf(stderr, "kernel_launch: note: %d CUs, occupancy %d blocks/CU (built for 256 CUs, 1 block/CU)\n", cus, per_cu);
        ready = (cus >= GRID) ? 1 : -1;
    }
    if (ready < 0) return;
    hipMemsetAsync((char*)d_ws + WS_CTL, 0, CTL_ZERO_BYTES, stream);
    Args a{};
    for (int i = 0; i < 25; ++i) a.in[i] = (const float*)d_in[i];
    a.out = (float*)d_out; a.ws = (unsigned char*)d_ws;
#if MK_N_LAUNCHES == 1
    a.ph_lo = 0; a.ph_hi = N_PHASES;
    hipLaunchKernelGGL(fwd_kernel, dim3(GRID), dim3(NTHREADS), LDS_BYTES, stream, a);
#else
    for (int p = 0; p < N_PHASES; ++p) { a.ph_lo = p; a.ph_hi = p + 1; hipLaunchKernelGGL(fwd_kernel, dim3(GRID), dim3(NTHREADS), LDS_BYTES, stream, a); }
#endif
}
```

Measured before the change: 1.999 ms.

## Pipeline attention with triple-buffered K, rework prologue DFT, split ctx GEMMs

The attention inner loop becomes a software-pipelined schedule. K tiles are triple-buffered via inline global_load_lds. QK MFMAs, exp2, bf16 packing and PV MFMAs from the previous tile are interleaved under sched barriers to overlap math, exp and LDS traffic. The prologue Fourier-weight precompute uses a twiddle table and register-blocked f32x4 accumulation instead of scalar dot loops. Layer-0 context-token branch and output projections move to per-wave MFMA mini-blocks with a separate merge-gate buffer, and the phase dispatcher is rewritten as a flat loop with probe hooks (REPEAT_PHASE, PRO_PROBE). These changes add register pressure and scheduling fragility in exchange for better overlap.

Result: faster. 1.794 ms (-10.2%).

```diff
diff --git a/kernel.hip b/kernel.hip
--- a/kernel.hip
+++ b/kernel.hip
@@ -51,7 +51,8 @@
 constexpr size_t WS_QG = WS_R, WS_KIMG = WS_QG + SZ_QG, WS_VIMG = WS_KIMG + SZ_KIMG, WS_Z2 = WS_VIMG + SZ_KIMG, WS_UG = WS_Z2 + SZ_Z2, WS_VC = WS_UG + SZ_UG, WS_GS = WS_VC + SZ_UG;
 constexpr size_t WS_MS = WS_R;
 constexpr size_t WS_END = WS_GS + SZ_GS;
-static_assert(WS_R + (size_t)MT * 3072 * 2 <= 256 * MiB && WS_END <= 256 * MiB, "d_ws map");
+constexpr size_t WS_MSC = 224 * MiB;
+static_assert(WS_R + (size_t)MT * 3072 * 2 <= 256 * MiB && WS_END <= WS_MSC && WS_MSC + (size_t)MCTX * 3072 * 2 <= 256 * MiB, "d_ws map");
 
 __device__ __forceinline__ unsigned f2bf(float f) { unsigned u = __builtin_bit_cast(unsigned, f); return (u + 0x7fffu + ((u >> 16) & 1u)) >> 16; }
 __device__ __forceinline__ unsigned pk2(float lo, float hi) { return f2bf(lo) | (f2bf(hi) << 16); }
@@ -304,11 +305,11 @@
 __device__ __forceinline__ float cos2pi(int a, int n) { return cospif(2.0f * (float)a / (float)n); }
 __device__ __forceinline__ float sin2pi(int a, int n) { return sinpif(2.0f * (float)a / (float)n); }
 
-__device__ __forceinline__ void ph0_prologue(const Args& a, LAS unsigned char* lds, int tid, int lane, int wave, int vcu) {
+__device__ __forceinline__ void ph0_prologue(const Args& a, LAS unsigned char* lds, int tid, int lane, int wave, int vcu, int pmask) {
     unsigned char* ws = a.ws;
     const int gw = vcu * NWAVES + wave, NGW = GRID * NWAVES;
     const int gt = vcu * NTHREADS + tid, NGT = GRID * NTHREADS;
-    {
+    if (pmask & 1) {
         LAS float* scr = (LAS float*)(lds + wave * 16384);
         constexpr int I_WIN_N = DEPTH * 208 * 16;
         constexpr int I_BR_N = DEPTH * 32 * 16;
@@ -335,30 +336,45 @@
         }
     }
     __syncthreads();
-    {
+    if (pmask & 2) {
         LAS float* Wb = (LAS float*)lds;
-        LAS float* Tt = Wb + 64 * 65;
-        LAS float* Wf = Tt + 64 * 2 * 65;
-        LAS float* tc = Wf + 64 * 65;
+        LAS float* TR = Wb + 64 * 65;
+        LAS float* Tt = TR + 64 * 128;
+        LAS float* Wf = Tt + 64 * 132;
         for (int it = vcu; it < DEPTH * 4 * 16; it += GRID) {
             const int l = it / 64, g = (it >> 4) & 3, kb = it & 15;
             const float* win = a.in[I_WIN] + (size_t)l * DM * INW; const float* wf = a.in[I_WF] + (size_t)(l * 4 + g) * 64 * 64;
-            for (int e = tid; e < 4096; e += NTHREADS) { const int r = e >> 6, c = e & 63; Wb[r * 65 + c] = win[(size_t)(64 * kb + r) * INW + OFF_F + 64 * g + c]; Wf[r * 65 + c] = wf[r * 64 + c]; }
-            if (tid < 64) { tc[tid] = cos2pi(tid, 64); tc[64 + tid] = sin2pi(tid, 64); }
+            for (int e = tid; e < 4096; e += NTHREADS) { const int r = e >> 6, c = e & 63; Wb[r * 65 + c] = win[(size_t)(64 * kb + r) * INW + OFF_F + 64 * g + c]; Wf[e] = wf[e]; }
+            for (int e = tid; e < 64 * 128; e += NTHREADS) { const int c = e >> 7, ri = (e >> 6) & 1, cp = e & 63; const int ph = (c * cp) & 63; TR[e] = ri ? -sin2pi(ph, 64) : cos2pi(ph, 64); }
             __syncthreads();
-            for (int e = tid; e < 64 * 128; e += NTHREADS) { const int k = e >> 7, ri = (e >> 6) & 1, cp = e & 63; float s = 0.f;
-                for (int c = 0; c < 64; ++c) s += Wb[k * 65 + c] * tc[ri * 64 + ((c * cp) & 63)];
-                Tt[(k * 2 + ri) * 65 + cp] = ri ? -s : s; }
+            const int tk = tid >> 5, tn = tid & 31;
+            { f32x4 acc[4];
+#pragma unroll
+              for (int i = 0; i < 4; ++i) acc[i] = (f32x4){0.f, 0.f, 0.f, 0.f};
+#pragma unroll 4
+              for (int c = 0; c < 64; ++c) { const f32x4 bv = *(const LAS f32x4*)(TR + c * 128 + 4 * tn);
+#pragma unroll
+                  for (int i = 0; i < 4; ++i) acc[i] += bv * Wb[(4 * tk + i) * 65 + c]; }
+#pragma unroll
+              for (int i = 0; i < 4; ++i) *(LAS f32x4*)(Tt + (4 * tk + i) * 132 + 4 * tn) = acc[i]; }
             __syncthreads();
-            bf16_t* dst = (bf16_t*)(ws + WS_WIN) + (size_t)l * NPHYS * DM;
-            for (int e = tid; e < 128 * 64; e += NTHREADS) { const int k = e & 63, rd = e >> 6, ri = rd >> 6, d = rd & 63; float s = 0.f;
-                for (int cp = 0; cp < 64; ++cp) s += Tt[(k * 2 + ri) * 65 + cp] * Wf[cp * 65 + d];
-                const int ch = 64 * g + d, prow = 6 * 256 + ri * 256 + (ch & ~31) + invperm32(ch & 31);
-                dst[(size_t)prow * DM + 64 * kb + k] = (bf16_t)f2bf(s); }
+            { const int ri = tn >> 4, td = tn & 15;
+              f32x4 acc[4];
+#pragma unroll
+              for (int i = 0; i < 4; ++i) acc[i] = (f32x4){0.f, 0.f, 0.f, 0.f};
+#pragma unroll 4
+              for (int cp = 0; cp < 64; ++cp) { const f32x4 bv = *(const LAS f32x4*)(Wf + cp * 64 + 4 * td);
+#pragma unroll
+                  for (int i = 0; i < 4; ++i) acc[i] += bv * Tt[(4 * tk + i) * 132 + ri * 64 + cp]; }
+              bf16_t* dst = (bf16_t*)(ws + WS_WIN) + (size_t)l * NPHYS * DM;
+#pragma unroll
+              for (int e = 0; e < 4; ++e) { const int ch = 64 * g + 4 * td + e, prow = 6 * 256 + ri * 256 + (ch & ~31) + invperm32(ch & 31);
+                  u32x2 w; w.x = pk2(acc[0][e], acc[1][e]); w.y = pk2(acc[2][e], acc[3][e]);
+                  *(u32x2*)(dst + (size_t)prow * DM + 64 * kb + 4 * tk) = w; } }
             __syncthreads();
         }
     }
-    {
+    if (pmask & 4) {
         float* ropec = (float*)(ws + WS_ROPE); float* ropes = ropec + 2048;
         for (int e = gt; e < 2048; e += NGT) { const int pos = e >> 4, f = e & 15; const float freq = powf(10000.0f, -(float)(2 * f) / 32.0f); const float ang = (float)pos * freq; ropec[e] = cosf(ang); ropes[e] = sinf(ang); }
         f32x2* tw = (f32x2*)(ws + WS_TW);
@@ -380,7 +396,7 @@
             const float lam_init = 0.8f - 0.6f * expf(-0.3f * (float)l);
             float* lam = (float*)(ws + WS_LAM); lam[2 * l] = expf(s1) - expf(s2) + lam_init; lam[2 * l + 1] = 1.0f - lam_init; }
     }
-    {
+    if (pmask & 8) {
         float* part = (float*)(ws + WS_MODP);
         for (int it = gw; it < DEPTH * 12 * 32; it += NGW) {
             const int l = it / 384, q = it % 384, cc = q >> 5, kc = q & 31; const int col = 256 * cc + 4 * lane;
@@ -529,7 +545,7 @@
                     else {
 #pragma unroll
                         for (int e = 0; e < 4; ++e) { p0[e] = fast_sigmoid(p0[e]); p1[e] = fast_sigmoid(p1[e]); }
-                        dst = ws + WS_MS + ((size_t)row * 3072 + 256 * (pn - 14) + lc) * 2; }
+                        dst = ctx ? ws + WS_MSC + ((size_t)(row - MLAT) * 3072 + 256 * (pn - 14) + lc) * 2 : ws + WS_MS + ((size_t)row * 3072 + 256 * (pn - 14) + lc) * 2; }
                     u32x4 w; w.x = cvt_pk_bf16(p0.x, p0.y); w.y = cvt_pk_bf16(p0.z, p0.w); w.z = cvt_pk_bf16(p1.x, p1.y); w.w = cvt_pk_bf16(p1.z, p1.w);
                     *(u32x4*)dst = w;
                 }
@@ -583,6 +599,42 @@
     }
 };
 
+
+__device__ __forceinline__ f32x4 mini_block(const bf16_t* A, int lda, const bf16_t* Bt, int ldb, int m0, int n0, int k0, int nk, int fr, int fq, f32x4 acc) {
+    const bf16_t* ap = A + (size_t)(m0 + fr) * lda + k0 + 8 * fq; const bf16_t* bp = Bt + (size_t)(n0 + fr) * ldb + k0 + 8 * fq;
+#pragma unroll 8
+    for (int s = 0; s < nk; s += 32) acc = __builtin_amdgcn_mfma_f32_16x16x32_bf16(*(const bf16x8*)(bp + s), *(const bf16x8*)(ap + s), acc, 0, 0, 0);
+    return acc;
+}
+__device__ __forceinline__ int mini_lcol(int n0, int fq) { return (n0 & ~31) + 8 * fq + 4 * ((n0 >> 4) & 1); }
+__device__ __forceinline__ void ctx_merge_gates(unsigned char* ws, const bf16_t* Wl, int gw, int lane) {
+    const int fr = lane & 15, fq = lane >> 4; const bf16_t* H = (const bf16_t*)(ws + WS_H); bf16_t* MS = (bf16_t*)(ws + WS_MS);
+    for (int blk = gw; blk < 32 * 192; blk += GRID * NWAVES) { const int m0 = MLAT + 16 * (blk & 31), n0 = 16 * (blk >> 5);
+        const f32x4 acc = mini_block(H, DM, Wl + (size_t)(14 * 256) * DM, DM, m0, n0, 0, DM, fr, fq, (f32x4){0.f, 0.f, 0.f, 0.f});
+        u32x2 w; w.x = cvt_pk_bf16(fast_sigmoid(acc[0]), fast_sigmoid(acc[1])); w.y = cvt_pk_bf16(fast_sigmoid(acc[2]), fast_sigmoid(acc[3]));
+        *(u32x2*)(MS + (size_t)(m0 + fr) * 3072 + mini_lcol(n0, fq)) = w; }
+}
+__device__ __forceinline__ void ctx_branch_proj(unsigned char* ws, const bf16_t* Wbr, int gw, int lane) {
+    const int fr = lane & 15, fq = lane >> 4; const bf16_t* A = (const bf16_t*)(ws + WS_A); const bf16_t* MS = (const bf16_t*)(ws + WS_MSC) - (size_t)MLAT * 3072; bf16_t* Y = (bf16_t*)(ws + WS_H);
+    for (int blk = gw; blk < 32 * 64; blk += GRID * NWAVES) { const int m0 = MLAT + 16 * (blk & 31), n0 = 16 * (blk >> 5); const int lc = mini_lcol(n0, fq);
+        f32x4 y = {0.f, 0.f, 0.f, 0.f};
+#pragma unroll
+        for (int seg = 0; seg < 3; ++seg) { const int k0 = seg == 0 ? 0 : (seg == 1 ? 512 : 768), nk = seg == 0 ? 512 : 256;
+            const f32x4 acc = mini_block(A, DM, Wbr, DM, m0, n0, k0, nk, fr, fq, (f32x4){0.f, 0.f, 0.f, 0.f});
+            const u32x2 mg = *(const u32x2*)(MS + (size_t)(m0 + fr) * 3072 + seg * 1024 + lc);
+            y[0] += acc[0] * bflo(mg.x); y[1] += acc[1] * bfhi(mg.x); y[2] += acc[2] * bflo(mg.y); y[3] += acc[3] * bfhi(mg.y); }
+        u32x2 w; w.x = cvt_pk_bf16(y[0], y[1]); w.y = cvt_pk_bf16(y[2], y[3]);
+        *(u32x2*)(Y + (size_t)(m0 + fr) * DM + lc) = w; }
+}
+__device__ __forceinline__ void ctx_out_proj(unsigned char* ws, const bf16_t* Wout, const float* ctx_in, const float* gate_ctx, int gw, int lane) {
+    const int fr = lane & 15, fq = lane >> 4; const bf16_t* Y = (const bf16_t*)(ws + WS_H); float* C1 = (float*)(ws + WS_CTX1);
+    for (int blk = gw; blk < 32 * 64; blk += GRID * NWAVES) { const int m0 = MLAT + 16 * (blk & 31), n0 = 16 * (blk >> 5);
+        const f32x4 acc = mini_block(Y, DM, Wout, DM, m0, n0, 0, DM, fr, fq, (f32x4){0.f, 0.f, 0.f, 0.f});
+        const size_t off = (size_t)(m0 - MLAT + fr) * DM + n0 + 4 * fq;
+        const f32x4 g = *(const f32x4*)(gate_ctx + n0 + 4 * fq), x = *(const f32x4*)(ctx_in + off);
+        *(f32x4*)(C1 + off) = x + g * acc; }
+}
+
 typedef short v4i16_t __attribute__((ext_vector_type(4)));
 __device__ __forceinline__ s16x4 vtr(LAS const unsigned char* p) { return __builtin_bit_cast(s16x4, __builtin_amdgcn_ds_read_tr16_b64_v4i16((LAS v4i16_t*)p)); }
 __device__ __forceinline__ int tr_lane_off(int lane) { return ((lane >> 4) & 1) * 32 + (lane & 3) * 8 + (4 * (lane >> 5) + ((lane & 15) >> 2)) * 64; }
@@ -731,7 +783,9 @@
     __syncthreads();
 }
 
-__device__ __forceinline__ void attn_unit(const Args& a, int l, LAS unsigned char* lds, int b, int h, int qrow0, int t0, int nt, int tid, int lane, int wave) {
+__device__ __forceinline__ void glds16(const void* gsrc, unsigned lds_dst) { unsigned keep;
+    asm volatile("s_mov_b32 %0, m0\n\ts_mov_b32 m0, %2\n\ts_nop 0\n\tglobal_load_lds_dwordx4 %1, off\n\ts_mov_b32 m0, %0" : "=&s"(keep) : "v"(gsrc), "s"(lds_dst) : "memory"); }
+__device__ __forceinline__ void attn_unit(const Args& a, int l, LAS unsigned char* lds, int b, int h, int qrow0, int t0, int nt, int tid, int lane, int wave, bool dry) {
     unsigned char* ws = a.ws;
     const int comp = wave >> 2, qg = wave & 3, hi = lane >> 5, r32 = lane & 31;
     const bf16_t* Qg = (const bf16_t*)(ws + WS_QG);
@@ -741,42 +795,97 @@
     { const bf16_t* qp = Qg + ((size_t)(qrow0 + 32 * qg + r32) * 4 + h) * 128 + comp * 64 + 8 * hi;
 #pragma unroll
       for (int d0 = 0; d0 < 4; ++d0) qr[d0] = *(const bf16x8*)(qp + 16 * d0); }
+    asm volatile("" : "+v"(qr[0]), "+v"(qr[1]), "+v"(qr[2]), "+v"(qr[3]));
     f32x16 o[4];
 #pragma unroll
     for (int d = 0; d < 4; ++d) o[d] = f32x16{};
     float lsum = 0.f;
     const int lo = tr_lane_off(lane);
-#define ATT_DMA(t, buf) do { const unsigned char* ks_ = kimg + (size_t)(t) * 16384 + wave * 2048 + lane * 16; const unsigned char* vs_ = vimg + (size_t)(t) * 16384 + wave * 2048 + lane * 16; \
-        LAS unsigned char* kd_ = lds + (buf) * 32768 + wave * 2048; \
-        __builtin_amdgcn_global_load_lds((const unsigned*)ks_, (LAS unsigned*)kd_, 16, 0, 0); __builtin_amdgcn_global_load_lds((const unsigned*)(ks_ + 1024), (LAS unsigned*)(kd_ + 1024), 16, 0, 0); \
-        __builtin_amdgcn_global_load_lds((const unsigned*)vs_, (LAS unsigned*)(kd_ + 16384), 16, 0, 0); __builtin_amdgcn_global_load_lds((const unsigned*)(vs_ + 1024), (LAS unsigned*)(kd_ + 16384 + 1024), 16, 0, 0); } while (0)
-    ATT_DMA(t0, 0);
-    VM_WAIT(); __syncthreads();
-    for (int t = 0; t < nt; ++t) {
-        const int buf = t & 1;
-        if (t + 1 < nt) ATT_DMA(t0 + t + 1, buf ^ 1);
-        LAS const unsigned char* kb = lds + buf * 32768 + comp * 8192 + hi * 1024 + r32 * 16;
-        LAS const unsigned char* vb = lds + buf * 32768 + 16384 + lo;
-        f32x16 c0 = f32x16{}, c1 = f32x16{};
-#pragma unroll
-        for (int d0 = 0; d0 < 4; ++d0) {
-            const bf16x8 k0 = *(const LAS bf16x8*)(kb + d0 * 2048), k1 = *(const LAS bf16x8*)(kb + d0 * 2048 + 512);
-            c0 = MFMA32(k0, qr[d0], c0); c1 = MFMA32(k1, qr[d0], c1);
+    const unsigned lds0 = (unsigned)(uintptr_t)lds;
+    constexpr int KSL = 16384, VBASE = 3 * KSL;
+#define ATT_DMA_K(t, slotb) do { const unsigned char* s_ = kimg + (size_t)(t) * 16384 + wave * 2048 + lane * 16; const unsigned d_ = (unsigned)__builtin_amdgcn_readfirstlane((int)(lds0 + (slotb) + wave * 2048)); \
+        glds16(s_, d_); glds16(s_ + 1024, d_ + 1024); } while (0)
+#define ATT_DMA_V(t, slotb) do { const unsigned char* s_ = vimg + (size_t)(t) * 16384 + wave * 2048 + lane * 16; const unsigned d_ = (unsigned)__builtin_amdgcn_readfirstlane((int)(lds0 + VBASE + (slotb) + wave * 2048)); \
+        glds16(s_, d_); glds16(s_ + 1024, d_ + 1024); } while (0)
+#define ATT_WAIT_BAR(N) asm volatile("s_waitcnt vmcnt(" #N ") lgkmcnt(0)\n\ts_barrier" ::: "memory")
+#define SBAR() __builtin_amdgcn_sched_barrier(0)
+#define PIN(x) asm volatile("" : "+v"(x))
+    LAS const unsigned char* kp0 = lds + comp * 8192 + hi * 1024 + r32 * 16;
+    LAS const unsigned char* vp0 = lds + VBASE + lo;
+    bf16x8 kf[8];
+#define KRD(j, slotb) do { kf[j] = *(const LAS bf16x8*)(kp0 + (slotb) + ((j) >> 1) * 2048 + ((j) & 1) * 512); } while (0)
+    f32x16 pA0 = f32x16{}, pA1 = f32x16{}, pB0, pB1;
+    u32x4 pw0, pw1, pw2, pw3;
+    bf16x8 vA[8], vB[8];
+    int sl_prev = 0, sl_cur = 0, sl_next = KSL;
+#define ROT() do { sl_prev = sl_cur; sl_cur = sl_next; sl_next = (sl_next == 2 * KSL) ? 0 : sl_next + KSL; } while (0)
+    ATT_DMA_K(t0, 0); ATT_DMA_V(t0, 0); ATT_DMA_K(t0 + 1, KSL); ATT_DMA_K(t0 + 2, 2 * KSL);
+    ATT_WAIT_BAR(0);
+#pragma unroll
+    for (int j = 0; j < 8; ++j) KRD(j, 0);
+    ATT_WAIT_BAR(0);
+#define PKW(P, B) cvt_pk_bf16(P[B], P[B + 1])
+#define EX(v) __builtin_amdgcn_exp2f(v)
+#define GAPA(i, C, CIN, a0, a1, a2, a3, W0, W1, PWV) do { vA[i] = bfrag(vpp_ + (i) * 1024); SBAR(); \
+        C = MFMA32(kf[i], qr[(i) >> 1], CIN); sacc += a0; sacc += a1; sacc += a2; sacc += a3; PIN(sacc); W0; W1; PIN(PWV); SBAR(); } while (0)
+#define GAPB_V(j, d, PWV, X, B) do { o[d] = MFMA32(__builtin_bit_cast(bf16x8, PWV), vA[j], o[d]); X[B] = EX(X[B]); X[B + 1] = EX(X[B + 1]); PIN(X); vB[j] = bfrag(vpp_ + (8 + (j)) * 1024); SBAR(); } while (0)
+#define GAPB_K(j, d, PWV, X, B) do { o[d] = MFMA32(__builtin_bit_cast(bf16x8, PWV), vB[(j) - 8], o[d]); X[B] = EX(X[B]); X[B + 1] = EX(X[B + 1]); PIN(X); KRD((j) - 8, sl_next); SBAR(); } while (0)
+    const f32x16 zero16 = f32x16{};
+#define STEP(C0, C1, P0, P1, t) do { SBAR(); \
+        LAS const unsigned char* vpp_ = vp0 + sl_prev; float sacc = 0.f; \
+        GAPA(0, C0, zero16, P0[0], P0[1], P0[2], P0[3],     pw0[0] = PKW(P0, 0),  pw0[1] = PKW(P0, 2),  pw0); \
+        GAPA(1, C1, zero16, P0[4], P0[5], P0[6], P0[7],     pw0[2] = PKW(P0, 4),  pw0[3] = PKW(P0, 6),  pw0); \
+        GAPA(2, C0, C0,     P0[8], P0[9], P0[10], P0[11],   pw1[0] = PKW(P0, 8),  pw1[1] = PKW(P0, 10), pw1); \
+        GAPA(3, C1, C1,     P0[12], P0[13], P0[14], P0[15], pw1[2] = PKW(P0, 12), pw1[3] = PKW(P0, 14), pw1); \
+        GAPA(4, C0, C0,     P1[0], P1[1], P1[2], P1[3],     pw2[0] = PKW(P1, 0),  pw2[1] = PKW(P1, 2),  pw2); \
+        GAPA(5, C1, C1,     P1[4], P1[5], P1[6], P1[7],     pw2[2] = PKW(P1, 4),  pw2[3] = PKW(P1, 6),  pw2); \
+        GAPA(6, C0, C0,     P1[8], P1[9], P1[10], P1[11],   pw3[0] = PKW(P1, 8),  pw3[1] = PKW(P1, 10), pw3); \
+        GAPA(7, C1, C1,     P1[12], P1[13], P1[14], P1[15], pw3[2] = PKW(P1, 12), pw3[3] = PKW(P1, 14), pw3); \
+        lsum += sacc; \
+        if ((t) + 3 < nt) ATT_DMA_K(t0 + (t) + 3, sl_cur); \
+        if ((t) + 1 < nt) ATT_DMA_V(t0 + (t) + 1, sl_next); \
+        SBAR(); \
+        GAPB_V(0, 0, pw0, C0, 0);  GAPB_V(1, 0, pw1, C0, 2);  GAPB_V(2, 0, pw2, C0, 4);  GAPB_V(3, 0, pw3, C0, 6); \
+        GAPB_V(4, 1, pw0, C0, 8);  GAPB_V(5, 1, pw1, C0, 10); GAPB_V(6, 1, pw2, C0, 12); GAPB_V(7, 1, pw3, C0, 14); \
+        GAPB_K(8, 2, pw0, C1, 0);  GAPB_K(9, 2, pw1, C1, 2);  GAPB_K(10, 2, pw2, C1, 4); GAPB_K(11, 2, pw3, C1, 6); \
+        GAPB_K(12, 3, pw0, C1, 8); GAPB_K(13, 3, pw1, C1, 10); GAPB_K(14, 3, pw2, C1, 12); GAPB_K(15, 3, pw3, C1, 14); \
+        if ((t) + 3 < nt) ATT_WAIT_BAR(4); else ATT_WAIT_BAR(0); \
+        ROT(); } while (0)
+#pragma unroll 1
+    for (int t = 0; t < nt; t += 2) {
+        STEP(pB0, pB1, pA0, pA1, t);
+        STEP(pA0, pA1, pB0, pB1, t + 1);
+    }
+    {
+        float sacc = 0.f;
+#pragma unroll
+        for (int r = 0; r < 16; ++r) sacc += pA0[r] + pA1[r];
+        lsum += sacc;
+        pw0 = (u32x4){PKW(pA0, 0), PKW(pA0, 2), PKW(pA0, 4), PKW(pA0, 6)}; pw1 = (u32x4){PKW(pA0, 8), PKW(pA0, 10), PKW(pA0, 12), PKW(pA0, 14)};
+        pw2 = (u32x4){PKW(pA1, 0), PKW(pA1, 2), PKW(pA1, 4), PKW(pA1, 6)}; pw3 = (u32x4){PKW(pA1, 8), PKW(pA1, 10), PKW(pA1, 12), PKW(pA1, 14)};
+        LAS const unsigned char* vpp_ = vp0 + sl_prev;
+#pragma unroll
+        for (int d = 0; d < 4; ++d) {
+            const bf16x8 f0 = bfrag(vpp_ + (d * 4 + 0) * 1024), f1 = bfrag(vpp_ + (d * 4 + 1) * 1024), f2 = bfrag(vpp_ + (d * 4 + 2) * 1024), f3 = bfrag(vpp_ + (d * 4 + 3) * 1024);
+            o[d] = MFMA32(__builtin_bit_cast(bf16x8, pw0), f0, o[d]); o[d] = MFMA32(__builtin_bit_cast(bf16x8, pw1), f1, o[d]);
+            o[d] = MFMA32(__builtin_bit_cast(bf16x8, pw2), f2, o[d]); o[d] = MFMA32(__builtin_bit_cast(bf16x8, pw3), f3, o[d]);
         }
-        float ps = 0.f;
-#pragma unroll
-        for (int r = 0; r < 16; ++r) { c0[r] = __builtin_amdgcn_exp2f(c0[r]); c1[r] = __builtin_amdgcn_exp2f(c1[r]); ps += c0[r] + c1[r]; }
-        lsum += ps;
-        u32x4 pw[4];
-#pragma unroll
-        for (int e = 0; e < 4; ++e) { pw[0][e] = cvt_pk_bf16(c0[2 * e], c0[2 * e + 1]); pw[1][e] = cvt_pk_bf16(c0[8 + 2 * e], c0[9 + 2 * e]); pw[2][e] = cvt_pk_bf16(c1[2 * e], c1[2 * e + 1]); pw[3][e] = cvt_pk_bf16(c1[8 + 2 * e], c1[9 + 2 * e]); }
-#pragma unroll
-        for (int d = 0; d < 4; ++d)
-#pragma unroll
-            for (int s = 0; s < 4; ++s) o[d] = MFMA32(__builtin_bit_cast(bf16x8, pw[s]), bfrag(vb + (d * 4 + s) * 1024), o[d]);
-        VM_WAIT(); __syncthreads();
-    }
-#undef ATT_DMA
+    }
+    ATT_WAIT_BAR(0);
+#undef ATT_DMA_K
+#undef ATT_DMA_V
+#undef ATT_WAIT_BAR
+#undef SBAR
+#undef PIN
+#undef KRD
+#undef ROT
+#undef PKW
+#undef EX
+#undef GAPA
+#undef GAPB_V
+#undef GAPB_K
+#undef STEP
+    if (dry) return;
     LAS float* ost = (LAS float*)lds;
     LAS float* lw = (LAS float*)(lds + 72 * 1024);
     lsum += __shfl_xor(lsum, 32);
@@ -821,7 +930,10 @@
     __syncthreads();
 }
 
-constexpr int N_PHASES = 15;
+#ifndef REPEAT_PHASE
+#define REPEAT_PHASE (-1)
+#endif
+constexpr int N_PHASES = 15 + (REPEAT_PHASE >= 0 ? 1 : 0);
 __global__ void __launch_bounds__(NTHREADS, 2) fwd_kernel(Args args) {
     extern __shared__ __attribute__((aligned(16))) unsigned char lds_raw[];
     LAS unsigned char* lds = (LAS unsigned char*)lds_raw;
@@ -834,79 +946,67 @@
     XcdBarrier bar; bar.bar = (unsigned*)(ws + WS_CTL) + CW_BAR; bar.x = 0; bar.st = nullptr;
     const bool one_launch = (args.ph_hi - args.ph_lo) > 1;
     if (one_launch) bar = xcd_barrier_post((unsigned*)(ws + WS_CTL) + CW_BAR, MISC + 8);
-    const int lo = args.ph_lo, hi = args.ph_hi;
+#ifndef REPEAT_PHASE
+#define REPEAT_PHASE (-1)
+#endif
+#ifndef PRO_PROBE
+#define PRO_PROBE 15
+#endif
 #ifndef PHMASK
 #define PHMASK 0xffff
 #endif
 #define EN(b) (((PHMASK) >> (b)) & 1)
-#define IN(k) (lo <= (k) && (k) < hi)
 #define LAUNDER() int tid_ = tid, vcu_ = vcu; asm volatile("" : "+v"(tid_)); asm volatile("" : "+s"(vcu_)); const int lane_ = tid_ & 63, wave_ = __builtin_amdgcn_readfirstlane(tid_ >> 6); (void)lane_; (void)wave_
-#define SEAM(k) do { if (IN(k) && IN((k) + 1)) { XcdBarrier b2_ = bar; asm volatile("" : "+s"(b2_.bar)); xcd_barrier(b2_); } } while (0)
-
-    if (EN(0) && IN(0)) { LAUNDER(); ph0_prologue(args, lds, tid_, lane_, wave_, vcu_); SEAM(0); }
-    if (EN(1) && IN(1)) { LAUNDER(); prepass(args, 0, lds, tid_, lane_, wave_, vcu_); SEAM(1); }
 #pragma unroll 1
-    for (int l = 0; l < DEPTH; ++l) {
-        const int pb = l == 0 ? 2 : 9;
+    for (int pc = args.ph_lo; pc < args.ph_hi; ++pc) {
+        const int ph = (REPEAT_PHASE >= 0 && pc > REPEAT_PHASE) ? pc - 1 : pc;
+        const int l = ph >= 8 ? 1 : 0;
+        const bool second = (REPEAT_PHASE >= 0 && pc == REPEAT_PHASE + 1); (void)second;
+        const int kind = ph == 0 ? 6 : ((ph == 1 || ph == 8) ? 7 : (ph < 8 ? ph - 2 : ph - 9));
         const bf16_t* Wl = (const bf16_t*)(ws + WS_WIN) + (size_t)l * NPHYS * DM;
-        if (EN(2) && IN(pb)) {
-            LAUNDER();
+        LAUNDER();
+        if (kind == 6) { if (EN(0)) ph0_prologue(args, lds, tid_, lane_, wave_, vcu_, second ? PRO_PROBE : 15); }
+        else if (kind == 7) { if (EN(1)) prepass(args, ph == 1 ? 0 : 1, lds, tid_, lane_, wave_, vcu_); }
+        else if (kind == 0) { if (EN(2)) {
             pg8::Gemm g{(const bf16_t*)(ws + WS_H), Wl, DM, DM, 0, 0, 0, 16, 16, 16};
-            TileSched S{vcu_ >> 5, vcu_ & 31, 0, 14, 1, l == 0 ? 28 : 8, l == 0 ? 0 : 2, l == 0 ? 14 : 4};
+            TileSched S{vcu_ >> 5, vcu_ & 31, 0, 14, 1, l == 0 ? 52 : 8, l == 0 ? 0 : 2, l == 0 ? 26 : 4};
             EpiIn E{ws, args.in[I_GQ] + l * 64, args.in[I_GK] + l * 64, (const float*)(ws + WS_ROPE), (const float*)(ws + WS_ROPE) + 2048};
-            pg8::gemm_phase<EpiIn, TileSched, true, true>(lds, g, S, E, tid_);
-            SEAM(pb);
-        }
-        if (EN(3) && IN(pb + 1)) {
-            LAUNDER();
+            pg8::gemm_phase<EpiIn, TileSched, true, true>(lds, g, S, E, tid_); } }
+        else if (kind == 1) { if (EN(3)) {
             if (EN(8)) f1_unit(ws, lds, vcu_, tid_, lane_, wave_);
             const int nsgu = l == 0 ? 132 : 128;
             if (EN(9)) for (int cu = vcu_; cu < nsgu; cu += GRID) sgu_unit(args, l, lds, cu, tid_, lane_, wave_);
-            if (EN(10) && l == 0 && vcu_ >= 248) ctxf_unit(args, l, lds, vcu_ - 248, tid_, lane_, wave_);
-            SEAM(pb + 1);
-        }
-        if (EN(4) && IN(pb + 2)) {
-            LAUNDER();
-            if (EN(11)) f2_unit(args, l, lds, vcu_, tid_, lane_, wave_);
+            if (EN(10) && l == 0 && vcu_ >= 248) ctxf_unit(args, l, lds, vcu_ - 248, tid_, lane_, wave_); } }
+        else if (kind == 2) { if (EN(4)) {
+            if (EN(11) && !second) f2_unit(args, l, lds, vcu_, tid_, lane_, wave_);
             const int bh = vcu_ >> 5, qb = vcu_ & 31;
             if (EN(12)) {
                 const int nun = (l == 0 && qb < 2) ? 3 : 2;
 #pragma unroll 1
                 for (int ui = 0; ui < nun; ++ui) {
                     const int qrow0 = ui < 2 ? (bh >> 2) * SEQ + 256 * qb + 128 * ui : MLAT + (bh >> 2) * NCTX + 128 * qb;
-                    attn_unit(args, l, lds, bh >> 2, bh & 3, qrow0, ui < 2 ? 0 : SEQ / 64, ui < 2 ? NKT : NCTX / 64, tid_, lane_, wave_);
+                    attn_unit(args, l, lds, bh >> 2, bh & 3, qrow0, ui < 2 ? 0 : SEQ / 64, ui < 2 ? NKT : NCTX / 64, tid_, lane_, wave_, second);
                 }
-            }
-            SEAM(pb + 2);
-        }
-        if (EN(5) && IN(pb + 3)) {
-            LAUNDER();
+            } } }
+        else if (kind == 3) { if (EN(5)) {
             pg8::Gemm g{(const bf16_t*)(ws + WS_H), Wl, DM, DM, 0, 0, 0, 16, 16, 16};
-            TileSched S{vcu_ >> 5, vcu_ & 31, 14, 12, 1, l == 0 ? 24 : 0, 14, 12};
+            TileSched S{vcu_ >> 5, vcu_ & 31, 14, 12, 1, 0, 14, 12};
             EpiIn E{ws, nullptr, nullptr, nullptr, nullptr};
-            pg8::gemm_phase<EpiIn, TileSched, true, true>(lds, g, S, E, tid_);
-            SEAM(pb + 3);
-        }
-        if (EN(6) && IN(pb + 4)) {
-            LAUNDER();
+            pg8::gemm_phase<EpiIn, TileSched, true, true>(lds, g, S, E, tid_); } }
+        else if (kind == 4) { if (EN(6)) {
             pg8::Gemm g{(const bf16_t*)(ws + WS_A), (const bf16_t*)(ws + WS_WBR) + (size_t)l * DM * DM, DM, DM, 0, 512, 768, 8, 4, 4};
-            TileSched S{vcu_ >> 5, vcu_ & 31, 0, 4, 3, l == 0 ? 8 : 0, 0, 4};
+            TileSched S{vcu_ >> 5, vcu_ & 31, 0, 4, 3, 0, 0, 4};
+            if (l == 0) ctx_branch_proj(ws, (const bf16_t*)(ws + WS_WBR), vcu_ * NWAVES + wave_, lane_);
             EpiY E{(const bf16_t*)(ws + WS_MS), (bf16_t*)(ws + WS_H)};
-            pg8::gemm_phase<EpiY, TileSched, true, true>(lds, g, S, E, tid_);
-            SEAM(pb + 4);
-        }
-        if (EN(7) && IN(pb + 5)) {
-            LAUNDER();
+            pg8::gemm_phase<EpiY, TileSched, true, true>(lds, g, S, E, tid_); } }
+        else { if (EN(7)) {
             pg8::Gemm g{(const bf16_t*)(ws + WS_H), (const bf16_t*)(ws + WS_WOUT) + (size_t)l * DM * DM, DM, DM, 0, 0, 0, 16, 16, 16};
-            TileSched S{vcu_ >> 5, vcu_ & 31, 0, 4, 1, l == 0 ? 8 : 0, 0, 4};
+            TileSched S{vcu_ >> 5, vcu_ & 31, 0, 4, 1, 0, 0, 4};
+            if (l == 0) ctx_out_proj(ws, (const bf16_t*)(ws + WS_WOUT), args.in[I_CTX], (const float*)(ws + WS_MODF) + 2 * 3072 + 2048, vcu_ * NWAVES + wave_, lane_);
             EpiOut E{l == 0 ? args.in[I_X] : args.out, args.out, args.in[I_CTX], (float*)(ws + WS_CTX1), (const float*)(ws + WS_MODF) + (size_t)(l * 3) * 3072 + 2048};
-            pg8::gemm_phase<EpiOut, TileSched, true, true>(lds, g, S, E, tid_);
-            SEAM(pb + 5);
-        }
-        if (EN(1) && l == 0 && IN(8)) { LAUNDER(); prepass(args, 1, lds, tid_, lane_, wave_, vcu_); SEAM(8); }
-    }
-#undef IN
-#undef SEAM
+            pg8::gemm_phase<EpiOut, TileSched, true, true>(lds, g, S, E, tid_); } }
+        if (pc + 1 < args.ph_hi) { XcdBarrier b2_ = bar; asm volatile("" : "+s"(b2_.bar)); xcd_barrier(b2_); }
+    }
 }
 
 extern "C" void kernel_launch(void* const* d_in, const int* in_sizes, int n_in, void* d_out, int out_size, void* d_ws, size_t ws_size, hipStream_t stream) {
```
